# Optimization experiments

Measured on AMD Instinct MI355X. Metric: run time of the kernel, lower is better.

Reference implementation:

```python
"""Hybrid diffusion / flow-matching backbone layer over latent tokens with an un-noised context prefix.

Inputs:  x (BATCH, SEQ, D_MODEL) noisy latent tokens (flattened grid, row = t // GRID_W, col = t % GRID_W),
         c (BATCH, D_MODEL) conditioning vector, ctx (BATCH, CTX_LEN, D_MODEL) context tokens,
         c_ctx (D_MODEL,) learned constant conditioning for context tokens, plus all layer weights.
Output:  (BATCH, SEQ, D_MODEL) final-RMSNormed latent stream.

Per layer: adaLN-modulated RMSNorm -> single combined input projection feeding two parallel token mixers
(A: bidirectional chunked gated DeltaNet with centred short conv, row-major order;
 B: bidirectional chunked HGRN2 with state expansion, column-major order)
-> per-branch projection to D_MODEL, per-channel sigmoid gates, sum, one output projection -> gated residual;
adaLN-modulated RMSNorm -> PEER product-key expert retrieval FFN -> gated residual. Final RMSNorm.
Context tokens use the same weights, are modulated by c_ctx and read only context; each latent scan
starts from the final context state of its own direction.
"""
import math
import jax, jax.numpy as jnp
from jax import lax

D_MODEL = 1024
BATCH = 4
SEQ = 8192
DEPTH = 1

CTX_LEN = 256
GRID_W = 64
CHUNK = 64
EPS = 1e-6
A_HEADS = 8
A_DK = 128
A_DV = 128
A_CONV = 3
B_HEADS = 8
B_DK = 128
B_DV = 128
P_HEADS = 8
P_NKEYS = 128
P_EXPERTS = P_NKEYS * P_NKEYS
P_TOPK = 16
P_DQ = 128
P_BLOCK = 128

A_QKV = A_HEADS * (2 * A_DK + A_DV)
A_GATE = A_HEADS * A_DV
A_AB = 4 * A_HEADS
B_QK = B_HEADS * B_DK
B_V = B_HEADS * B_DV
MERGE_G = 2 * D_MODEL
SPLIT_IDX = (A_QKV,
             A_QKV + A_GATE,
             A_QKV + A_GATE + A_AB,
             A_QKV + A_GATE + A_AB + B_QK,
             A_QKV + A_GATE + A_AB + 3 * B_QK,
             A_QKV + A_GATE + A_AB + 3 * B_QK + B_V,
             A_QKV + A_GATE + A_AB + 3 * B_QK + 2 * B_V)
N_IN = A_QKV + A_GATE + A_AB + 3 * B_QK + 2 * B_V + MERGE_G


def _rmsnorm(x, w):
    xf = x.astype(jnp.float32)
    y = xf * lax.rsqrt(jnp.mean(xf * xf, axis=-1, keepdims=True) + EPS)
    return (y * w.astype(jnp.float32)).astype(x.dtype)


def _l2norm(x):
    return x * lax.rsqrt(jnp.sum(x * x, axis=-1, keepdims=True) + EPS)


def _modulate(xn, shift, scale):
    return xn * (1 + scale) + shift


def _heads(x, n_heads):
    b, l, _ = x.shape
    return x.reshape(b, l, n_heads, -1).transpose(0, 2, 1, 3)


def _unheads(x):
    b, h, l, d = x.shape
    return x.transpose(0, 2, 1, 3).reshape(b, l, h * d)


def _flip(t):
    return jnp.flip(t, axis=2)


def _short_conv(x, w):
    pad = w.shape[0] // 2
    return lax.conv_general_dilated(x, w[:, None, :].astype(x.dtype), window_strides=(1,),
                                    padding=[(pad, pad)], dimension_numbers=('NWC', 'WIO', 'NWC'),
                                    feature_group_count=x.shape[-1])


def _gdn_chunked(q, k, v, g, beta, s0):
    b, h, L, _ = q.shape
    dv = v.shape[-1]
    n = L // CHUNK
    q, k, v = (t.reshape(b, h, n, CHUNK, -1) for t in (q, k, v))
    g, beta = (t.reshape(b, h, n, CHUNK) for t in (g, beta))
    gc = jnp.cumsum(g, axis=-1)
    incl = jnp.tril(jnp.ones((CHUNK, CHUNK), bool))
    strict = jnp.tril(jnp.ones((CHUNK, CHUNK), bool), -1)
    diff = gc[..., :, None] - gc[..., None, :]
    decay = jnp.where(incl, jnp.exp(jnp.where(incl, diff, 0.0)), 0.0)
    kb = k * beta[..., None]
    m = jnp.where(strict, jnp.einsum('bhnid,bhnjd->bhnij', kb, k) * decay, 0.0)
    a = m + jnp.eye(CHUNK, dtype=m.dtype)
    rhs = jnp.concatenate([v * beta[..., None], kb * jnp.exp(gc)[..., None]], axis=-1)
    sol = lax.linalg.triangular_solve(a, rhs, left_side=True, lower=True, unit_diagonal=True)
    u, w = sol[..., :dv], sol[..., dv:]
    qk = jnp.einsum('bhnid,bhnjd->bhnij', q, k) * decay
    q_dec = q * jnp.exp(gc)[..., None]
    k_dec = k * jnp.exp(gc[..., -1:] - gc)[..., None]
    tot = jnp.exp(gc[..., -1])

    def step(S, xs):
        u_c, w_c, qd_c, kd_c, qk_c, tot_c = xs
        v_new = u_c - jnp.einsum('bhcd,bhdv->bhcv', w_c, S)
        o_c = jnp.einsum('bhcd,bhdv->bhcv', qd_c, S) + jnp.einsum('bhij,bhjv->bhiv', qk_c, v_new)
        S = tot_c[..., None, None] * S + jnp.einsum('bhcd,bhcv->bhdv', kd_c, v_new)
        return S, o_c

    xs = tuple(jnp.moveaxis(t, 2, 0) for t in (u, w, q_dec, k_dec, qk, tot))
    s_fin, o = lax.scan(step, s0, xs)
    return jnp.moveaxis(o, 0, 2).reshape(b, h, L, dv), s_fin


def _gla_chunked(q, k, v, logf, s0):
    b, h, L, _ = q.shape
    dv = v.shape[-1]
    n = L // CHUNK
    q, k, v, logf = (t.reshape(b, h, n, CHUNK, -1) for t in (q, k, v, logf))
    bc = jnp.cumsum(logf, axis=3)
    ref = bc[..., CHUNK // 2:CHUNK // 2 + 1, :]
    incl = jnp.tril(jnp.ones((CHUNK, CHUNK), bool))
    scores = jnp.einsum('bhnid,bhnjd->bhnij', q * jnp.exp(bc - ref), k * jnp.exp(ref - bc))
    scores = jnp.where(incl, scores, 0.0)
    o_intra = jnp.einsum('bhnij,bhnjv->bhniv', scores, v)
    q_dec = q * jnp.exp(bc)
    k_dec = k * jnp.exp(bc[..., -1:, :] - bc)
    tot = jnp.exp(bc[..., -1, :])

    def step(S, xs):
        qd_c, kd_c, v_c, tot_c = xs
        o_c = jnp.einsum('bhcd,bhdv->bhcv', qd_c, S)
        S = tot_c[..., :, None] * S + jnp.einsum('bhcd,bhcv->bhdv', kd_c, v_c)
        return S, o_c

    xs = tuple(jnp.moveaxis(t, 2, 0) for t in (q_dec, k_dec, v, tot))
    s_fin, o_inter = lax.scan(step, s0, xs)
    o = o_intra + jnp.moveaxis(o_inter, 0, 2)
    return o.reshape(b, h, L, dv), s_fin


def _gdn_branch(qkv, gate, ab, conv_w, a_log, dt_bias, norm_w, s0):
    f32 = jnp.float32
    dtype = qkv.dtype
    b, L, _ = qkv.shape
    qkv = jax.nn.silu(_short_conv(qkv, conv_w)).astype(f32)
    q, k, v = jnp.split(qkv, [A_HEADS * A_DK, 2 * A_HEADS * A_DK], axis=-1)
    q = _l2norm(_heads(q, A_HEADS)) * (A_DK ** -0.5)
    k = _l2norm(_heads(k, A_HEADS))
    v = _heads(v, A_HEADS)
    ab = ab.astype(f32).reshape(b, L, 4, A_HEADS).transpose(0, 2, 3, 1)
    g = -jnp.exp(a_log.astype(f32))[None, :, :, None] * jax.nn.softplus(
        ab[:, :2] + dt_bias.astype(f32)[None, :, :, None])
    beta = jax.nn.sigmoid(ab[:, 2:])
    o_f, s_f = _gdn_chunked(q, k, v, g[:, 0], beta[:, 0], s0[0])
    o_b, s_b = _gdn_chunked(_flip(q), _flip(k), _flip(v), _flip(g[:, 1]), _flip(beta[:, 1]), s0[1])
    o = o_f + _flip(o_b)
    o = _rmsnorm(o, norm_w) * jax.nn.silu(_heads(gate.astype(f32), A_HEADS))
    return _unheads(o).astype(dtype), (s_f, s_b)


def _hgrn2_branch(q, f2, i, gate, lb, norm_w, s0):
    f32 = jnp.float32
    dtype = q.dtype
    q = _heads(jax.nn.silu(q.astype(f32)), B_HEADS) * (B_DK ** -0.5)
    v = _heads(i.astype(f32), B_HEADS)
    lb = lb.astype(f32)

    def forget(fx):
        f = lb + (1 - lb) * jax.nn.sigmoid(fx)
        return _heads(jnp.log(f), B_HEADS), _heads(1 - f, B_HEADS)

    ff, fb = jnp.split(f2.astype(f32), 2, axis=-1)
    logf_f, k_f = forget(ff)
    logf_b, k_b = forget(fb)
    o_f, s_f = _gla_chunked(q, k_f, v, logf_f, s0[0])
    o_b, s_b = _gla_chunked(_flip(q), _flip(k_b), _flip(v), _flip(logf_b), s0[1])
    o = o_f + _flip(o_b)
    o = _rmsnorm(o, norm_w) * jax.nn.silu(_heads(gate.astype(f32), B_HEADS))
    return _unheads(o).astype(dtype), (s_f, s_b)


def _token_mixers(h, hc, need_ctx, w_in, conv_w, a_log, dt_bias, gdn_norm_w, lb, hg_norm_w, w_pa, w_pb, w_o):
    b, s, _ = h.shape
    rows = s // GRID_W
    qkv, ga, ab, qb, fb2, ib, gb, mg = jnp.split(h @ w_in, SPLIT_IDX, axis=-1)
    qkv_c, ga_c, ab_c, qb_c, fb2_c, ib_c, gb_c, mg_c = jnp.split(hc @ w_in, SPLIT_IDX, axis=-1)
    za = jnp.zeros((b, A_HEADS, A_DK, A_DV), jnp.float32)
    zb = jnp.zeros((b, B_HEADS, B_DK, B_DV), jnp.float32)
    oa_c, sa = _gdn_branch(qkv_c, ga_c, ab_c, conv_w, a_log, dt_bias, gdn_norm_w, (za, za))
    oa, _ = _gdn_branch(qkv, ga, ab, conv_w, a_log, dt_bias, gdn_norm_w, sa)
    to_col = lambda t: t.reshape(b, rows, GRID_W, -1).transpose(0, 2, 1, 3).reshape(b, s, -1)
    from_col = lambda t: t.reshape(b, GRID_W, rows, -1).transpose(0, 2, 1, 3).reshape(b, s, -1)
    ob_c, sb = _hgrn2_branch(qb_c, fb2_c, ib_c, gb_c, lb, hg_norm_w, (zb, zb))
    ob, _ = _hgrn2_branch(to_col(qb), to_col(fb2), to_col(ib), to_col(gb), lb, hg_norm_w, sb)
    ob = from_col(ob)

    def merge(o_a, o_b, gates):
        g_a, g_b = jnp.split(jax.nn.sigmoid(gates), 2, axis=-1)
        return (g_a * (o_a @ w_pa) + g_b * (o_b @ w_pb)) @ w_o

    mix = merge(oa, ob, mg)
    mix_c = merge(oa_c, ob_c, mg_c) if need_ctx else None
    return mix, mix_c


def _peer(h, w_query, sub_keys, expert_u, expert_v):
    b, s, d = h.shape
    n_tok = b * s
    t = h.reshape(n_tok, d)
    q = (t @ w_query).reshape(n_tok, P_HEADS, 2, P_DQ)
    sc = jnp.einsum('thcd,hckd->thck', q, sub_keys)
    s1, i1 = lax.top_k(sc[:, :, 0], P_TOPK)
    s2, i2 = lax.top_k(sc[:, :, 1], P_TOPK)
    cand = (s1[..., :, None] + s2[..., None, :]).reshape(n_tok, P_HEADS, P_TOPK * P_TOPK)
    top_s, top_i = lax.top_k(cand, P_TOPK)
    e1 = jnp.take_along_axis(i1, top_i // P_TOPK, axis=-1)
    e2 = jnp.take_along_axis(i2, top_i % P_TOPK, axis=-1)
    nb = n_tok // P_BLOCK
    experts = (e1 * P_NKEYS + e2).reshape(nb, P_BLOCK, P_HEADS * P_TOPK)
    gates = jax.nn.softmax(top_s.astype(jnp.float32), axis=-1).astype(h.dtype)
    gates = gates.reshape(nb, P_BLOCK, P_HEADS * P_TOPK)

    def block(args):
        tb, eb, gb = args
        act = jax.nn.gelu(jnp.einsum('td,tkd->tk', tb, expert_u[eb]), approximate=False) * gb
        return jnp.einsum('tk,tkd->td', act, expert_v[eb])

    y = lax.map(block, (t.reshape(nb, P_BLOCK, d), experts, gates))
    return y.reshape(b, s, d)


def setup_inputs(seed: int = 0) -> dict:
    key = jax.random.key(seed)
    ks = jax.random.split(key, 24)
    f32 = jnp.float32
    nrm = lambda k, shape, scale: jax.random.normal(k, shape, f32) * scale
    dt = jnp.exp(jax.random.uniform(ks[10], (DEPTH, 2, A_HEADS), f32, math.log(1e-3), math.log(1e-1)))
    return {
        'x': nrm(ks[0], (BATCH, SEQ, D_MODEL), 1.0),
        'c': nrm(ks[1], (BATCH, D_MODEL), 1.0),
        'ctx': nrm(ks[2], (BATCH, CTX_LEN, D_MODEL), 1.0),
        'c_ctx': nrm(ks[3], (D_MODEL,), 1.0),
        'w_ada': nrm(ks[4], (DEPTH, D_MODEL, 6 * D_MODEL), 0.5 * D_MODEL ** -0.5),
        'b_ada': nrm(ks[5], (DEPTH, 6 * D_MODEL), 0.02),
        'norm1_w': 1.0 + nrm(ks[6], (DEPTH, D_MODEL), 0.02),
        'w_in': nrm(ks[7], (DEPTH, D_MODEL, N_IN), D_MODEL ** -0.5),
        'conv_w': nrm(ks[8], (DEPTH, A_CONV, A_QKV), A_CONV ** -0.5),
        'a_log': jnp.log(jax.random.uniform(ks[9], (DEPTH, 2, A_HEADS), f32, 1.0, 16.0)),
        'dt_bias': dt + jnp.log(-jnp.expm1(-dt)),
        'gdn_norm_w': 1.0 + nrm(ks[11], (DEPTH, A_DV), 0.02),
        'lb_logits': nrm(ks[12], (DEPTH + 1, B_HEADS * B_DK), 0.1),
        'hg_norm_w': 1.0 + nrm(ks[13], (DEPTH, B_DV), 0.02),
        'w_pa': nrm(ks[14], (DEPTH, A_HEADS * A_DV, D_MODEL), (A_HEADS * A_DV) ** -0.5),
        'w_pb': nrm(ks[15], (DEPTH, B_HEADS * B_DV, D_MODEL), (B_HEADS * B_DV) ** -0.5),
        'w_o': nrm(ks[16], (DEPTH, D_MODEL, D_MODEL), D_MODEL ** -0.5),
        'norm2_w': 1.0 + nrm(ks[17], (DEPTH, D_MODEL), 0.02),
        'w_query': nrm(ks[18], (DEPTH, D_MODEL, P_HEADS * 2 * P_DQ), D_MODEL ** -0.5),
        'sub_keys': nrm(ks[19], (DEPTH, P_HEADS, 2, P_NKEYS, P_DQ), P_DQ ** -0.5),
        'expert_u': nrm(ks[20], (DEPTH, P_EXPERTS, D_MODEL), D_MODEL ** -0.5),
        'expert_v': nrm(ks[21], (DEPTH, P_EXPERTS, D_MODEL), D_MODEL ** -0.5),
        'final_norm_w': 1.0 + nrm(ks[22], (D_MODEL,), 0.02),
    }


def reference(x, c, ctx, c_ctx, w_ada, b_ada, norm1_w, w_in, conv_w, a_log, dt_bias, gdn_norm_w,
              lb_logits, hg_norm_w, w_pa, w_pb, w_o, norm2_w, w_query, sub_keys, expert_u, expert_v,
              final_norm_w):
    lb_all = jnp.cumsum(jax.nn.softmax(lb_logits.astype(jnp.float32), axis=0), axis=0)
    xc = ctx
    for l in range(DEPTH):
        last = l == DEPTH - 1
        mod = jax.nn.silu(c) @ w_ada[l] + b_ada[l]
        mod_c = jax.nn.silu(c_ctx) @ w_ada[l] + b_ada[l]
        sh1, sc1, g1, sh2, sc2, g2 = jnp.split(mod[:, None, :], 6, axis=-1)
        sh1c, sc1c, g1c, sh2c, sc2c, g2c = jnp.split(mod_c, 6, axis=-1)
        h = _modulate(_rmsnorm(x, norm1_w[l]), sh1, sc1)
        hc = _modulate(_rmsnorm(xc, norm1_w[l]), sh1c, sc1c)
        mix, mix_c = _token_mixers(h, hc, not last, w_in[l], conv_w[l], a_log[l], dt_bias[l], gdn_norm_w[l],
                                   lb_all[l], hg_norm_w[l], w_pa[l], w_pb[l], w_o[l])
        x = x + g1 * mix
        x = x + g2 * _peer(_modulate(_rmsnorm(x, norm2_w[l]), sh2, sc2),
                           w_query[l], sub_keys[l], expert_u[l], expert_v[l])
        if not last:
            xc = xc + g1c * mix_c
            xc = xc + g2c * _peer(_modulate(_rmsnorm(xc, norm2_w[l]), sh2c, sc2c),
                                  w_query[l], sub_keys[l], expert_u[l], expert_v[l])
    return _rmsnorm(x, final_norm_w)
```

## Files before the change

kernel.hip:

```cpp
#include <hip/hip_runtime.h>
#include <cstdio>
#include <cstdint>

#define GAS __attribute__((address_space(1)))
#define LAS __attribute__((address_space(3)))
typedef unsigned short bf16;
typedef unsigned v4u __attribute__((ext_vector_type(4)));
typedef unsigned v2u __attribute__((ext_vector_type(2)));
typedef float f32x4 __attribute__((ext_vector_type(4)));
typedef short bf16x8 __attribute__((ext_vector_type(8)));
typedef GAS unsigned gu32;
#define RLX_AGENT __ATOMIC_RELAXED, __HIP_MEMORY_SCOPE_AGENT
#define LDS_WAIT() asm volatile("s_waitcnt lgkmcnt(0)" ::: "memory")
#define VM_WAIT() asm volatile("s_waitcnt vmcnt(0)" ::: "memory")
typedef __bf16 hwbf2_t __attribute__((ext_vector_type(2)));
typedef float hwf2_t __attribute__((ext_vector_type(2)));
__device__ __forceinline__ unsigned f2bf(float f) { return (unsigned)__builtin_bit_cast(unsigned short, (__bf16)f); }
__device__ __forceinline__ unsigned pk2(float lo, float hi) { const hwf2_t v = {lo, hi}; return __builtin_bit_cast(unsigned, __builtin_convertvector(v, hwbf2_t)); }
__device__ __forceinline__ float bf2f(unsigned short b) { return __builtin_bit_cast(float, (unsigned)b << 16); }
__device__ __forceinline__ float bflo(unsigned w) { return __builtin_bit_cast(float, w << 16); }
__device__ __forceinline__ float bfhi(unsigned w) { return __builtin_bit_cast(float, w & 0xffff0000u); }
__device__ __forceinline__ float sigmoidf_(float x) { return __builtin_amdgcn_rcpf(1.f + __builtin_amdgcn_exp2f(x * -1.44269504089f)); }
__device__ __forceinline__ float siluf_(float x) { return x * __builtin_amdgcn_rcpf(1.f + __builtin_amdgcn_exp2f(x * -1.44269504089f)); }
__device__ __forceinline__ float softplusf_(float x) { return x > 20.f ? x : __builtin_amdgcn_logf(1.f + __builtin_amdgcn_exp2f(x * 1.44269504089f)) * 0.69314718056f; }
__device__ __forceinline__ float wave_sum(float v) {
#pragma unroll
    for (int o = 1; o < 64; o <<= 1) v += __shfl_xor(v, o);
    return v;
}
namespace pg8 {
#define PG8_LAS __attribute__((address_space(3)))
typedef unsigned short bf16_t;
typedef short bf16x8 __attribute__((ext_vector_type(8)));
typedef float f32x4 __attribute__((ext_vector_type(4)));
typedef unsigned u32x4 __attribute__((ext_vector_type(4)));
constexpr int BM = 256, BK = 64, HALF = 128, HTB = HALF * BK * 2  , STAGE_BYTES = 8 * HTB, NXCD = 8, WGM = 8;

__host__ __device__ __forceinline__ int lds_byte(int r, int c) { const int st = (r >> 4) * 2 + (c >> 5), rr = r & 15, cc = c & 31, ob = rr * 64 + cc * 2; return st * 1024 + (ob ^ (((ob >> 9) & 1) << 5)); }
__host__ __device__ __forceinline__ void stage_rc(int b, int& R, int& C) { const int st = b / 1024, sb = b % 1024, swz = sb ^ (((sb >> 9) & 1) << 5); R = (st >> 1) * 16 + swz / 64; C = (st & 1) * 32 + (swz % 64) / 2; }
__host__ __device__ __forceinline__ int perm32(int rho) { const int n = rho >> 4, i = rho & 15; return 8 * (i >> 2) + 4 * n + (i & 3); }

struct Unit { int pm, pn; };
struct Gemm { const bf16_t* A; const bf16_t* Bt; int M, N, K; };

struct StaticOrder {
    int nM, nN, nwg, G, c;
    __host__ __device__ void init(int M, int N, int G_, int c_) { nM = M / BM; nN = N / BM; nwg = nM * nN; G = G_; c = c_; }
    __host__ __device__ bool next(int i, Unit& u) const {
        const long L = (long)i * G + c; if (L >= nwg) return false;
        int wgid = (int)L; { const int q = nwg / NXCD, r = nwg % NXCD, xcd = wgid % NXCD, off = wgid / NXCD; wgid = (xcd < r ? xcd * (q + 1) : r * (q + 1) + (xcd - r) * q) + off; }
        const int nig = WGM * nN, gid = wgid / nig, fm = gid * WGM, gsz = (nM - fm) < WGM ? (nM - fm) : WGM;
        u.pm = fm + ((wgid % nig) % gsz); u.pn = (wgid % nig) / gsz; return true;
    }
    __device__ __forceinline__ void a_ready(const Unit&) const {}
    __device__ __forceinline__ void done(const Unit&) const {}
};

__device__ __forceinline__ unsigned cvt_pk_bf16(float lo, float hi) { unsigned r; asm volatile("v_cvt_pk_bf16_f32 %0, %1, %2" : "=v"(r) : "v"(lo), "v"(hi)); return r; }
typedef float f32x2 __attribute__((ext_vector_type(2)));
template <class Epi, class Sched, bool ALIGN_EPI = false, bool SP2 = false>
__device__ __forceinline__ void gemm_phase(PG8_LAS unsigned char* lds, const Gemm g, const Sched& S, const Epi& E) {
    int tid_ = threadIdx.x; asm volatile("" : "+v"(tid_));
    const int tid = tid_, wid = __builtin_amdgcn_readfirstlane(tid >> 6), lane = tid & 63, wr = wid >> 2, wc = wid & 3, fr = lane & 15, fq = lane >> 4;
    const int K = g.K, nt = K / BK;
    unsigned voffA[2], voffB[2];
#pragma unroll
    for (int i = 0; i < 2; ++i) { int R, C; stage_rc(tid * 16 + i * 8192, R, C); const int Rb = Epi::PERM ? ((R & ~31) + perm32(R & 31)) : R;
        voffA[i] = (unsigned)(R * K + C) * 2u; voffB[i] = (unsigned)(Rb * K + C) * 2u; }
    const size_t kstep = (size_t)(BK * 2);
    const size_t hstep = (size_t)HALF * K * 2;
    const size_t tstep = 2 * hstep;
    const unsigned ldsw = (unsigned)wid * 1024u;
    const int aoff = lds_byte(wr * 64 + fr, fq * 8), boff = lds_byte(wc * 32 + fr, fq * 8);
#define PG8_SA(b, h) (((b) * 2 + (h)) * HTB)
#define PG8_SB(b, h) ((4 + (b) * 2 + (h)) * HTB)
#define PG8_STAGE(bufoff, gbase, voff) do { _Pragma("unroll") for (int _i = 0; _i < 2; ++_i) \
        __builtin_amdgcn_global_load_lds((const unsigned*)((const char*)(gbase) + (voff)[_i]), (PG8_LAS unsigned*)(lds + (bufoff) + ldsw + _i * 8192), 16, 0, 0); } while (0)
#define PG8_LDA(dst, b, h) do { _Pragma("unroll") for (int m = 0; m < 4; ++m) _Pragma("unroll") for (int k = 0; k < 2; ++k) dst[m][k] = *(const PG8_LAS bf16x8*)(lds + PG8_SA(b, h) + aoff + m * 2048 + k * 1024); } while (0)
#define PG8_LDB(dst, b, h) do { _Pragma("unroll") for (int n = 0; n < 2; ++n) _Pragma("unroll") for (int k = 0; k < 2; ++k) dst[n][k] = *(const PG8_LAS bf16x8*)(lds + PG8_SB(b, h) + boff + n * 2048 + k * 1024); } while (0)
#define PG8_MMA(ai, bj, At, Bt) do { __builtin_amdgcn_s_setprio(1); _Pragma("unroll") for (int m = 0; m < 4; ++m) _Pragma("unroll") for (int n = 0; n < 2; ++n) _Pragma("unroll") for (int k = 0; k < 2; ++k) \
        acc[ai][bj][m][n] = __builtin_amdgcn_mfma_f32_16x16x32_bf16(Bt[n][k], At[m][k], acc[ai][bj][m][n], 0, 0, 0); __builtin_amdgcn_s_setprio(0); } while (0)
#define PG8_WAIT_V(n) asm volatile("s_waitcnt vmcnt(" #n ")" ::: "memory")
#define PG8_WAIT_L(n) asm volatile("s_waitcnt lgkmcnt(" #n ")" ::: "memory")
#define PG8_BAR __builtin_amdgcn_s_barrier()
#define PG8_SCHED __builtin_amdgcn_sched_barrier(0)
    Unit cur, nxt; int ui = 0;
    if (!S.next(0, cur)) return;
    f32x4 acc[2][2][4][2];
#pragma unroll
    for (int a = 0; a < 2; ++a)
#pragma unroll
        for (int b = 0; b < 2; ++b)
#pragma unroll
            for (int m = 0; m < 4; ++m)
#pragma unroll
                for (int n = 0; n < 2; ++n) acc[a][b][m][n] = (f32x4){0.f, 0.f, 0.f, 0.f};
    bf16x8 At[4][2], B0[2][2], B1[2][2];
    const char* cA = (const char*)g.A + (size_t)cur.pm * tstep; const char* cB = (const char*)g.Bt + (size_t)cur.pn * tstep;
    S.a_ready(cur);
    if constexpr (SP2) {
        PG8_STAGE(PG8_SB(0, 0), cB, voffB); PG8_STAGE(PG8_SB(0, 1), cB + hstep, voffB); PG8_STAGE(PG8_SA(0, 0), cA, voffA); PG8_STAGE(PG8_SA(0, 1), cA + hstep, voffA);
        if (wr == 1) PG8_BAR;
        PG8_WAIT_V(2); PG8_BAR;
        PG8_STAGE(PG8_SB(1, 0), cB + kstep, voffB); PG8_STAGE(PG8_SA(1, 0), cA + kstep, voffA); PG8_STAGE(PG8_SB(1, 1), cB + hstep + kstep, voffB);
        PG8_WAIT_V(6); PG8_BAR;
    } else {
        PG8_STAGE(PG8_SB(0, 0), cB, voffB); PG8_STAGE(PG8_SA(0, 0), cA, voffA); PG8_STAGE(PG8_SB(0, 1), cB + hstep, voffB); PG8_STAGE(PG8_SA(0, 1), cA + hstep, voffA);
        if (wr == 1) PG8_BAR;
        PG8_WAIT_V(4); PG8_BAR;
        PG8_STAGE(PG8_SB(1, 0), cB + kstep, voffB); PG8_STAGE(PG8_SA(1, 0), cA + kstep, voffA); PG8_STAGE(PG8_SB(1, 1), cB + hstep + kstep, voffB);
        PG8_WAIT_V(6); PG8_BAR;
    }
    for (;;) {
        const bool has_next = S.next(ui + 1, nxt);
        const char* nA = has_next ? (const char*)g.A + (size_t)nxt.pm * tstep : cA; const char* nB = has_next ? (const char*)g.Bt + (size_t)nxt.pn * tstep : cB;
        for (int t = 0; t < nt; t += 2) {
            const bool last = (t == nt - 2);
            if constexpr (Epi::MIDK) { if (t == nt / 2) E.midk(acc, cur, wr, wc, fr, fq); }
            const char* a1 = cA + (size_t)(t + 1) * kstep;
            const char* a2 = last ? nA : cA + (size_t)(t + 2) * kstep; const char* b2 = last ? nB : cB + (size_t)(t + 2) * kstep;
            const char* a3 = a2 + kstep; const char* b3 = b2 + kstep;
            if (last && has_next) S.a_ready(nxt);
            if constexpr (SP2) {
            PG8_LDB(B0, 0, 0); PG8_LDB(B1, 0, 1); PG8_SCHED; PG8_LDA(At, 0, 0); PG8_STAGE(PG8_SA(1, 1), a1 + hstep, voffA);
            PG8_WAIT_V(8); PG8_WAIT_L(0); PG8_BAR; PG8_MMA(0, 0, At, B0); PG8_MMA(0, 1, At, B1); PG8_BAR; PG8_SCHED;
            PG8_LDA(At, 0, 1); PG8_STAGE(PG8_SB(0, 0), b2, voffB); PG8_STAGE(PG8_SB(0, 1), b2 + hstep, voffB); PG8_STAGE(PG8_SA(0, 0), a2, voffA);
            PG8_WAIT_V(8); PG8_WAIT_L(0); PG8_BAR; PG8_MMA(1, 0, At, B0); PG8_MMA(1, 1, At, B1); PG8_BAR; PG8_SCHED;
            PG8_LDB(B0, 1, 0); PG8_LDB(B1, 1, 1); PG8_SCHED; PG8_LDA(At, 1, 0); PG8_STAGE(PG8_SA(0, 1), a2 + hstep, voffA);
            PG8_WAIT_V(8); PG8_WAIT_L(0); PG8_BAR; PG8_MMA(0, 0, At, B0); PG8_MMA(0, 1, At, B1); PG8_BAR; PG8_SCHED;
            PG8_LDA(At, 1, 1); PG8_STAGE(PG8_SB(1, 0), b3, voffB); PG8_STAGE(PG8_SB(1, 1), b3 + hstep, voffB); PG8_STAGE(PG8_SA(1, 0), a3, voffA);
            PG8_WAIT_V(8); PG8_WAIT_L(0); PG8_BAR; PG8_MMA(1, 0, At, B0); PG8_MMA(1, 1, At, B1); PG8_BAR; PG8_SCHED;
            } else {
            PG8_LDB(B0, 0, 0); PG8_SCHED; PG8_LDA(At, 0, 0); PG8_STAGE(PG8_SA(1, 1), a1 + hstep, voffA);
            PG8_WAIT_L(8); PG8_BAR; PG8_WAIT_L(0); PG8_MMA(0, 0, At, B0); PG8_BAR; PG8_SCHED;
            PG8_LDB(B1, 0, 1); PG8_STAGE(PG8_SB(0, 0), b2, voffB);
            PG8_BAR; PG8_WAIT_L(0); PG8_MMA(0, 1, At, B1); PG8_BAR;
            PG8_LDA(At, 0, 1); PG8_STAGE(PG8_SA(0, 0), a2, voffA);
            PG8_BAR; PG8_WAIT_L(0); PG8_MMA(1, 0, At, B0); PG8_BAR; PG8_SCHED;
            PG8_STAGE(PG8_SB(0, 1), b2 + hstep, voffB);
            PG8_WAIT_V(6); PG8_BAR; PG8_MMA(1, 1, At, B1); PG8_BAR;
            PG8_LDB(B0, 1, 0); PG8_SCHED; PG8_LDA(At, 1, 0); PG8_STAGE(PG8_SA(0, 1), a2 + hstep, voffA);
            PG8_WAIT_L(8); PG8_BAR; PG8_WAIT_L(0); PG8_MMA(0, 0, At, B0); PG8_BAR; PG8_SCHED;
            PG8_LDB(B1, 1, 1); PG8_STAGE(PG8_SB(1, 0), b3, voffB);
            PG8_BAR; PG8_WAIT_L(0); PG8_MMA(0, 1, At, B1); PG8_BAR;
            PG8_LDA(At, 1, 1); PG8_STAGE(PG8_SA(1, 0), a3, voffA);
            PG8_BAR; PG8_WAIT_L(0); PG8_MMA(1, 0, At, B0); PG8_BAR; PG8_SCHED;
            PG8_STAGE(PG8_SB(1, 1), b3 + hstep, voffB);
            PG8_WAIT_V(6); PG8_BAR; PG8_MMA(1, 1, At, B1); PG8_BAR;
            }
        }
        if constexpr (ALIGN_EPI) { if (wr == 0) PG8_BAR; }
        if constexpr (!Epi::AFTER_DRAIN) { E(acc, cur, wr, wc, fr, fq); S.done(cur); }
        if (!has_next) break;
#pragma unroll
        for (int a = 0; a < 2; ++a)
#pragma unroll
            for (int b = 0; b < 2; ++b)
#pragma unroll
                for (int m = 0; m < 4; ++m)
#pragma unroll
                    for (int n = 0; n < 2; ++n) acc[a][b][m][n] = (f32x4){0.f, 0.f, 0.f, 0.f};
        cur = nxt; cA = nA; cB = nB; ++ui;
        if constexpr (ALIGN_EPI) { if (wr == 1) PG8_BAR; }
    }
    PG8_WAIT_V(0);
    if constexpr (!ALIGN_EPI) { if (wr == 0) PG8_BAR; }
    PG8_BAR;
    if constexpr (Epi::AFTER_DRAIN) { E.fused(acc, cur, wr, wc, fr, fq, lds, wid, lane); S.done(cur); }
#undef PG8_SA
#undef PG8_SB
#undef PG8_STAGE
#undef PG8_LDA
#undef PG8_LDB
#undef PG8_MMA
#undef PG8_WAIT_V
#undef PG8_WAIT_L
#undef PG8_BAR
#undef PG8_SCHED
}
}
#define XB_TMO      128
#define XB_XCNT(j)  (256  + 64 * (j))
#define XB_XSUB(j)  (1280 + 64 * (j))
#define XB_XGEN(j)  (2304 + 64 * (j))
#define XB_TOP      3328
#define XB_TOPGEN   3392
#define XCD_BAR_WORDS 3456
#define XB_SPIN_CAP (1u << 22)

__device__ __forceinline__ unsigned xb_ld(unsigned* p)              { return __hip_atomic_load(p, __ATOMIC_RELAXED, __HIP_MEMORY_SCOPE_AGENT); }
__device__ __forceinline__ unsigned xb_add(unsigned* p, unsigned v) { return __hip_atomic_fetch_add(p, v, __ATOMIC_RELAXED, __HIP_MEMORY_SCOPE_AGENT); }
__device__ __forceinline__ unsigned xb_xcc_id() { return (unsigned)__builtin_amdgcn_s_getreg((3 << 11) | 20) & 0xFu; }
#define XB_SPIN(cond, bar) do { unsigned _sp = 0; while (cond) { __builtin_amdgcn_s_sleep(1); \
    if ((++_sp & 255u) == 0u) { if (xb_ld(&(bar)[XB_TMO])) break; if (_sp > XB_SPIN_CAP) { atomicAdd(&(bar)[XB_TMO], 1u); break; } } } } while (0)

struct XcdBarrier {
    unsigned* bar; unsigned x;
    volatile LAS unsigned* st;
};

__device__ __forceinline__ XcdBarrier xcd_barrier_post(unsigned* bar, volatile LAS unsigned* st) {
    XcdBarrier b; b.bar = bar; b.x = xb_xcc_id(); b.st = st;
    if (threadIdx.x == 0) (void)xb_add(&bar[XB_XCNT(b.x)], 1u);
    return b;
}
__device__ __forceinline__ void xcd_barrier_complete(unsigned* bar, unsigned x, unsigned& nloc, unsigned& nx) {
    const unsigned G = gridDim.x * gridDim.y * gridDim.z;
    unsigned sum, cnt, mine, sp = 0u;
    for (;;) {
        sum = 0u; cnt = 0u; mine = 0u;
#pragma unroll
        for (unsigned j = 0; j < 16; ++j) { const unsigned c = xb_ld(&bar[XB_XCNT(j)]); sum += c; cnt += (c > 0u) ? 1u : 0u; mine = (j == x) ? c : mine; }
        if (sum == G) break;
        __builtin_amdgcn_s_sleep(1);
        if ((++sp & 255u) == 0u) { if (xb_ld(&bar[XB_TMO])) break; if (sp > XB_SPIN_CAP) { atomicAdd(&bar[XB_TMO], 1u); break; } }
    }
    nloc = mine > 0u ? mine : 1u; nx = cnt > 0u ? cnt : 1u;
}

__device__ __forceinline__ void xcd_barrier(const XcdBarrier& b) {
    asm volatile("s_waitcnt vmcnt(0)" ::: "memory");
    __syncthreads();
    if (threadIdx.x == 0) {
        unsigned* bar = b.bar;
        __builtin_amdgcn_s_waitcnt(0);
        unsigned nloc = b.st[0], nx = b.st[1];
        if (nloc == 0u) { xcd_barrier_complete(bar, b.x, nloc, nx); b.st[0] = nloc; b.st[1] = nx; }
        const unsigned old = xb_add(&bar[XB_XSUB(b.x)], 1u);
        const unsigned gen = old / nloc;
        if (old + 1u == (gen + 1u) * nloc) {
            __builtin_amdgcn_fence(__ATOMIC_RELEASE, "agent");
            asm volatile("s_waitcnt vmcnt(0)" ::: "memory");
            const unsigned og = xb_add(&bar[XB_TOP], 1u);
            const unsigned tg = og / nx;
            if (og + 1u == (tg + 1u) * nx) xb_add(&bar[XB_TOPGEN], 1u);
            else XB_SPIN(xb_ld(&bar[XB_TOPGEN]) == tg, bar);
            __builtin_amdgcn_fence(__ATOMIC_ACQUIRE, "agent");
            xb_add(&bar[XB_XGEN(b.x)], 1u);
            asm volatile("s_waitcnt vmcnt(0)" ::: "memory");
        } else {
            XB_SPIN(xb_ld(&bar[XB_XGEN(b.x)]) == gen, bar);
            __builtin_amdgcn_fence(__ATOMIC_ACQUIRE, "agent");
            asm volatile("s_waitcnt vmcnt(0)" ::: "memory");
        }
    }
    __syncthreads();
}
constexpr int NWAVES = 8, NT = 512;
constexpr int D = 1024, NB = 4, SEQ = 8192, CTX = 256;
constexpr int NCTX = NB * CTX;
constexpr int NLAT = NB * SEQ;
constexpr int NROW = NCTX + NLAT;
constexpr int NIN = 11296;
constexpr float EPS = 1e-6f;
constexpr float QSCALE = 0.08838834764831845f;
constexpr int C_QKV = 0, C_GA = 3072, C_AB = 4096, C_QB = 4128, C_GB = 8224, C_MG = 9248;
constexpr int NA = 3328;
constexpr int NPEER = 128;

constexpr size_t MiB = 1u << 20;
constexpr size_t WS_CTL = 0, CTL_ZERO_BYTES = 65536;
constexpr size_t WS_MOD = 65536, WS_LB = 196608, WS_SKB = 262144;
constexpr size_t WS_WTA = 1 * MiB, WS_WTB = 8 * MiB, WS_WTC = 16 * MiB, WS_WTPA = 24 * MiB, WS_WTPB = 26 * MiB, WS_WTO = 28 * MiB, WS_WTQ = 30 * MiB;
constexpr size_t WS_H = 34 * MiB;
constexpr size_t WS_AB = 100 * MiB;
constexpr size_t WS_R1 = 105 * MiB;
constexpr size_t WS_OB = 369 * MiB;
constexpr size_t WS_QKVC = 303 * MiB;
constexpr size_t WS_WTF = 16 * MiB;
__host__ __device__ constexpr size_t ws_eux(int x) { return x < 7 ? (size_t)(1 + 2 * x) * MiB : (size_t)509 * MiB; }
constexpr size_t WS_EV6 = 497 * MiB;
constexpr size_t WS_ESC = 15 * MiB;
constexpr size_t WS_GCB = 501 * MiB;
constexpr size_t WS_END = 511 * MiB;
constexpr int CW_BAR = 1024;

constexpr int RING_BYTES = 131072;
constexpr int LDS_BYTES = 147456;
constexpr int MISC_OFF = LDS_BYTES - 256;

__device__ __forceinline__ const float* late_arg(int i) {
    const __attribute__((address_space(4))) char* kp = (const __attribute__((address_space(4))) char*)__builtin_amdgcn_kernarg_segment_ptr();
    asm volatile("" : "+s"(kp));
    return (const float*)*(const GAS float* const __attribute__((address_space(4)))*)(kp + 8 * i);
}
struct Frame {
    LAS unsigned char* lds;
    int tid, lane, wave, G;
    const float *x, *c, *ctx, *c_ctx, *w_ada, *b_ada, *norm1_w, *w_in, *conv_w, *a_log, *dt_bias, *gdn_norm_w, *lb_logits, *hg_norm_w, *w_pa, *w_pb, *w_o, *norm2_w, *w_query,
        *sub_keys, *expert_u, *expert_v, *final_norm_w;
    float* out; unsigned char* ws;
};

namespace pg8 {
struct EpiStore {
    static constexpr bool PERM = true, AFTER_DRAIN = false, MIDK = false;
    bf16_t* O; int ldc;
    __device__ __forceinline__ void operator()(const f32x4 (&acc)[2][2][4][2], const Unit& u, int wr, int wc, int fr, int fq) const {
        asm volatile("" : "+v"(fr), "+v"(fq));
        const int row0 = u.pm * BM + wr * 64 + fr, col0 = u.pn * BM + wc * 32 + 8 * fq;
#pragma unroll
        for (int ai = 0; ai < 2; ++ai)
#pragma unroll
            for (int m = 0; m < 4; ++m) { bf16_t* rowp = O + (size_t)(row0 + ai * HALF + m * 16) * ldc + col0;
#pragma unroll
                for (int bj = 0; bj < 2; ++bj) { const f32x4 v0 = acc[ai][bj][m][0], v1 = acc[ai][bj][m][1];
                    u32x4 w; w.x = cvt_pk_bf16(v0[0], v0[1]); w.y = cvt_pk_bf16(v0[2], v0[3]); w.z = cvt_pk_bf16(v1[0], v1[1]); w.w = cvt_pk_bf16(v1[2], v1[3]);
                    *(u32x4*)(rowp + bj * HALF) = w; } }
    }
};
struct EpiScoreT {
    static constexpr bool PERM = true, AFTER_DRAIN = false, MIDK = false;
    unsigned short* O;
    __device__ __forceinline__ void operator()(const f32x4 (&acc)[2][2][4][2], const Unit& u, int wr, int wc, int fr, int fq) const {
        asm volatile("" : "+v"(fr), "+v"(fq));
#pragma unroll
        for (int ai = 0; ai < 2; ++ai) {
            const int tb = u.pm * 4 + ai * 2 + wr;
#pragma unroll
            for (int bj = 0; bj < 2; ++bj) {
                unsigned short* bp = O + ((size_t)(tb * 8 + u.pn) * 2 + bj) * 8192 + (wc * 32 + 8 * fq) * 64 + 4 * fr;
#pragma unroll
                for (int n = 0; n < 2; ++n)
#pragma unroll
                    for (int i = 0; i < 4; ++i) {
                        const unsigned lo = (unsigned)__builtin_bit_cast(unsigned short, (_Float16)acc[ai][bj][0][n][i]) | ((unsigned)__builtin_bit_cast(unsigned short, (_Float16)acc[ai][bj][1][n][i]) << 16);
                        const unsigned hi = (unsigned)__builtin_bit_cast(unsigned short, (_Float16)acc[ai][bj][2][n][i]) | ((unsigned)__builtin_bit_cast(unsigned short, (_Float16)acc[ai][bj][3][n][i]) << 16);
                        *(v2u*)(bp + (4 * n + i) * 64) = (v2u){lo, hi}; }
            }
        }
    }
};
struct EpiB {
    static constexpr bool PERM = true, AFTER_DRAIN = false, MIDK = false;
    bf16_t* O; const float* LB;
    __device__ __forceinline__ void operator()(const f32x4 (&acc)[2][2][4][2], const Unit& u, int wr, int wc, int fr, int fq) const {
        asm volatile("" : "+v"(fr), "+v"(fq));
        const int row0 = u.pm * BM + wr * 64 + fr, col0 = u.pn * BM + wc * 32 + 8 * fq;
        const int kind = u.pn < 4 ? 0 : (u.pn < 12 ? 1 : 2);
#pragma unroll
        for (int bj = 0; bj < 2; ++bj) {
            float lb[8];
#pragma unroll
            for (int e = 0; e < 8; ++e) lb[e] = kind == 1 ? LB[(col0 + bj * HALF + e) & 1023] : 0.f;
#pragma unroll
            for (int ai = 0; ai < 2; ++ai)
#pragma unroll
                for (int m = 0; m < 4; ++m) {
                    const int r = row0 + ai * HALF + m * 16; int b, p;
                    if (r < 1024) { b = r >> 8; p = r & 255; } else { const int rr = r - 1024, t = rr & 8191; b = rr >> 13; p = 256 + (t & 63) * 128 + (t >> 6); }
                    const int hh = (u.pn & 3) * 2 + bj, part = u.pn >> 2;
                    bf16_t* rowp = O + ((((size_t)(b * 8 + hh) * 8448 + p) * 4 + part) * 128 + wc * 32 + 8 * fq);
                    float v[8];
#pragma unroll
                    for (int e = 0; e < 4; ++e) { v[e] = acc[ai][bj][m][0][e]; v[4 + e] = acc[ai][bj][m][1][e]; }
                    if (kind == 0) {
#pragma unroll
                        for (int e = 0; e < 8; ++e) v[e] = siluf_(v[e]) * 0.08838834764831845f;
                    } else if (kind == 1) {
#pragma unroll
                        for (int e = 0; e < 8; ++e) v[e] = __builtin_amdgcn_logf(lb[e] + (1.f - lb[e]) * sigmoidf_(v[e]));
                    }
                    u32x4 w; w.x = cvt_pk_bf16(v[0], v[1]); w.y = cvt_pk_bf16(v[2], v[3]); w.z = cvt_pk_bf16(v[4], v[5]); w.w = cvt_pk_bf16(v[6], v[7]);
                    *(u32x4*)rowp = w; }
        }
    }
};
struct EpiC {
    static constexpr bool PERM = true, AFTER_DRAIN = false, MIDK = false;
    bf16_t* G; const bf16_t* OA; bf16_t* OAN; bf16_t* OB; const float* wa; const float* wb; PG8_LAS float* P;
    __device__ __forceinline__ void operator()(const f32x4 (&acc)[2][2][4][2], const Unit& u, int wr, int wc, int fr, int fq) const {
        asm volatile("" : "+v"(fr), "+v"(fq));
        const int row0 = u.pm * BM + wr * 64 + fr;
        if (u.pn >= 8) {
            const int col0 = (u.pn - 8) * BM + wc * 32 + 8 * fq;
#pragma unroll
            for (int ai = 0; ai < 2; ++ai)
#pragma unroll
                for (int m = 0; m < 4; ++m) { bf16_t* rowp = G + (size_t)(row0 + ai * HALF + m * 16) * 2048 + col0;
#pragma unroll
                    for (int bj = 0; bj < 2; ++bj) { const f32x4 v0 = acc[ai][bj][m][0], v1 = acc[ai][bj][m][1];
                        u32x4 w; w.x = cvt_pk_bf16(v0[0], v0[1]); w.y = cvt_pk_bf16(v0[2], v0[3]); w.z = cvt_pk_bf16(v1[0], v1[1]); w.w = cvt_pk_bf16(v1[2], v1[3]);
                        *(u32x4*)(rowp + bj * HALF) = w; } }
            return;
        }
        const bool isB = (u.pn >> 2) != 0; const float* nw = isB ? wb : wa;
        const int col0 = (u.pn & 3) * BM + wc * 32 + 8 * fq;
        const unsigned BWD = 32768u * 1024u;
        const bf16_t* SRC = isB ? (const bf16_t*)OB : OA;
        const unsigned sb0 = isB ? (unsigned)(2 * (u.pn & 3)) * (8192u * 128u) + wc * 32u + 8u * fq : (unsigned)((2 * (u.pn & 3)) * 4 + wc) * (32768u * 32u) + 8u * fq;
        const unsigned sbj = isB ? 8192u * 128u : 4u * 32768u * 32u;
#pragma unroll
        for (int am = 0; am < 4; ++am) { const int ai = am >> 1, mh = am & 1;
            u32x4 f[2][2], b[2][2];
#pragma unroll
            for (int mm = 0; mm < 2; ++mm) { const unsigned grow = (unsigned)(u.pm * BM + ai * HALF + wr * 64 + (2 * mh + mm) * 16 + fr);
                const unsigned tt = grow & 8191u, rofs = isB ? ((grow >> 13) * (8u * 8192u) + (tt & 63u) * 128u + (tt >> 6)) * 128u : grow * 32u;
#pragma unroll
                for (int bj = 0; bj < 2; ++bj) { const bf16_t* sp = SRC + (sb0 + bj * sbj + rofs); f[mm][bj] = *(const u32x4*)sp; b[mm][bj] = *(const u32x4*)(sp + BWD); } }
#pragma unroll
            for (int mm = 0; mm < 2; ++mm) { const int rl = ai * HALF + wr * 64 + (2 * mh + mm) * 16 + fr;
#pragma unroll
                for (int bj = 0; bj < 2; ++bj) { float ss = 0.f;
#pragma unroll
                    for (int e = 0; e < 4; ++e) { const float x0 = bflo(f[mm][bj][e]) + bflo(b[mm][bj][e]), x1 = bfhi(f[mm][bj][e]) + bfhi(b[mm][bj][e]); ss += x0 * x0 + x1 * x1; }
                    ss += __shfl_xor(ss, 16); ss += __shfl_xor(ss, 32);
                    if (fq == 0) P[(rl * 2 + bj) * 4 + wc] = ss; } }
            asm volatile("" ::: "memory");
        }
        asm volatile("s_waitcnt lgkmcnt(0)" ::: "memory"); __builtin_amdgcn_s_barrier(); asm volatile("" ::: "memory");
#pragma unroll
        for (int am = 0; am < 4; ++am) { const int ai = am >> 1, mh = am & 1;
            u32x4 f[2][2], b[2][2];
#pragma unroll
            for (int mm = 0; mm < 2; ++mm) { const unsigned grow = (unsigned)(u.pm * BM + ai * HALF + wr * 64 + (2 * mh + mm) * 16 + fr);
                const unsigned tt = grow & 8191u, rofs = isB ? ((grow >> 13) * (8u * 8192u) + (tt & 63u) * 128u + (tt >> 6)) * 128u : grow * 32u;
#pragma unroll
                for (int bj = 0; bj < 2; ++bj) { const bf16_t* sp = SRC + (sb0 + bj * sbj + rofs); f[mm][bj] = *(const u32x4*)sp; b[mm][bj] = *(const u32x4*)(sp + BWD); } }
            const f32x4 wlo = *(const f32x4*)(nw + wc * 32 + 8 * fq), whi = *(const f32x4*)(nw + wc * 32 + 8 * fq + 4);
            const float w8[8] = {wlo[0], wlo[1], wlo[2], wlo[3], whi[0], whi[1], whi[2], whi[3]};
#pragma unroll
            for (int mm = 0; mm < 2; ++mm) { const int m = 2 * mh + mm, rl = ai * HALF + wr * 64 + m * 16 + fr; const unsigned grow = (unsigned)(u.pm * BM + rl);
#pragma unroll
                for (int bj = 0; bj < 2; ++bj) {
                    bf16_t* dp = OAN + (grow * 2048u + (isB ? 1024u : 0u) + col0 + bj * HALF);
                    const f32x4 pp = *(const PG8_LAS f32x4*)(P + (rl * 2 + bj) * 4);
                    const float r = rsqrtf(((pp[0] + pp[1]) + (pp[2] + pp[3])) * (1.f / 128.f) + 1e-6f);
                    const f32x4 g0 = acc[ai][bj][m][0], g1 = acc[ai][bj][m][1];
                    float y[8];
#pragma unroll
                    for (int e = 0; e < 4; ++e) { const float gl = e < 2 ? g0[2 * e] : g1[2 * e - 4], gh = e < 2 ? g0[2 * e + 1] : g1[2 * e - 3];
                        y[2 * e] = (bflo(f[mm][bj][e]) + bflo(b[mm][bj][e])) * r * w8[2 * e] * siluf_(gl); y[2 * e + 1] = (bfhi(f[mm][bj][e]) + bfhi(b[mm][bj][e])) * r * w8[2 * e + 1] * siluf_(gh); }
                    u32x4 w; w.x = cvt_pk_bf16(y[0], y[1]); w.y = cvt_pk_bf16(y[2], y[3]); w.z = cvt_pk_bf16(y[4], y[5]); w.w = cvt_pk_bf16(y[6], y[7]);
                    *(u32x4*)dp = w; } }
            asm volatile("" ::: "memory");
        }
    }
};
struct EpiA {
    static constexpr bool PERM = true, AFTER_DRAIN = false, MIDK = false;
    bf16_t* O; float* AB; const float* a_log; const float* dt_bias;
    __device__ __forceinline__ void operator()(const f32x4 (&acc)[2][2][4][2], const Unit& u, int wr, int wc, int fr, int fq) const {
        asm volatile("" : "+v"(fr), "+v"(fq));
        const int row0 = u.pm * BM + wr * 64 + fr;
        if (u.pn < 12) {
            const int col0 = u.pn * BM + wc * 32 + 8 * fq;
#pragma unroll
            for (int ai = 0; ai < 2; ++ai)
#pragma unroll
                for (int m = 0; m < 4; ++m) { bf16_t* rowp = O + (size_t)(row0 + ai * HALF + m * 16) * 3072 + col0;
#pragma unroll
                    for (int bj = 0; bj < 2; ++bj) { const f32x4 v0 = acc[ai][bj][m][0], v1 = acc[ai][bj][m][1];
                        u32x4 w; w.x = cvt_pk_bf16(v0[0], v0[1]); w.y = cvt_pk_bf16(v0[2], v0[3]); w.z = cvt_pk_bf16(v1[0], v1[1]); w.w = cvt_pk_bf16(v1[2], v1[3]);
                        *(u32x4*)(rowp + bj * HALF) = w; } }
        } else if (wc == 0) {
            float al[8], db[8];
#pragma unroll
            for (int hh = 0; hh < 8; ++hh) { al[hh] = fq < 2 ? __expf(a_log[fq * 8 + hh]) : 0.f; db[hh] = fq < 2 ? dt_bias[fq * 8 + hh] : 0.f; }
#pragma unroll
            for (int ai = 0; ai < 2; ++ai)
#pragma unroll
                for (int m = 0; m < 4; ++m) { float* rowp = AB + (size_t)(row0 + ai * HALF + m * 16) * 32 + 8 * fq;
#pragma unroll
                    for (int n = 0; n < 2; ++n) { const f32x4 v = acc[ai][0][m][n]; f32x4 o;
#pragma unroll
                        for (int i = 0; i < 4; ++i) o[i] = fq < 2 ? -al[4 * n + i] * softplusf_(v[i] + db[4 * n + i]) : sigmoidf_(v[i]);
                        *(f32x4*)(rowp + 4 * n) = o; } }
        }
    }
};
struct EpiGate {
    static constexpr bool PERM = true, AFTER_DRAIN = false, MIDK = false;
    bf16_t* O; const bf16_t* G; int goff; const bf16_t* ADD;
    __device__ __forceinline__ void operator()(const f32x4 (&acc)[2][2][4][2], const Unit& u, int wr, int wc, int fr, int fq) const {
        asm volatile("" : "+v"(fr), "+v"(fq));
        const int row0 = u.pm * BM + wr * 64 + fr, col0 = u.pn * BM + wc * 32 + 8 * fq;
#pragma unroll
        for (int ai = 0; ai < 2; ++ai) {
            u32x4 g[4][2], a[4][2];
#pragma unroll
            for (int m = 0; m < 4; ++m)
#pragma unroll
                for (int bj = 0; bj < 2; ++bj) { const size_t row = (size_t)(row0 + ai * HALF + m * 16); const int col = col0 + bj * HALF;
                    g[m][bj] = *(const u32x4*)(G + row * 2048 + goff + col);
                    a[m][bj] = ADD ? *(const u32x4*)(ADD + row * 1024 + col) : (u32x4){0u, 0u, 0u, 0u}; }
#pragma unroll
            for (int m = 0; m < 4; ++m)
#pragma unroll
                for (int bj = 0; bj < 2; ++bj) { const size_t row = (size_t)(row0 + ai * HALF + m * 16); const int col = col0 + bj * HALF;
                    const u32x4 gg = g[m][bj], aa = a[m][bj];
                    const f32x4 v0 = acc[ai][bj][m][0], v1 = acc[ai][bj][m][1];
                    float r[8];
                    r[0] = sigmoidf_(bflo(gg.x)) * v0[0] + bflo(aa.x); r[1] = sigmoidf_(bfhi(gg.x)) * v0[1] + bfhi(aa.x);
                    r[2] = sigmoidf_(bflo(gg.y)) * v0[2] + bflo(aa.y); r[3] = sigmoidf_(bfhi(gg.y)) * v0[3] + bfhi(aa.y);
                    r[4] = sigmoidf_(bflo(gg.z)) * v1[0] + bflo(aa.z); r[5] = sigmoidf_(bfhi(gg.z)) * v1[1] + bfhi(aa.z);
                    r[6] = sigmoidf_(bflo(gg.w)) * v1[2] + bflo(aa.w); r[7] = sigmoidf_(bfhi(gg.w)) * v1[3] + bfhi(aa.w);
                    u32x4 w; w.x = cvt_pk_bf16(r[0], r[1]); w.y = cvt_pk_bf16(r[2], r[3]); w.z = cvt_pk_bf16(r[4], r[5]); w.w = cvt_pk_bf16(r[6], r[7]);
                    *(u32x4*)(O + row * 1024 + col) = w; }
            asm volatile("" ::: "memory");
        }
    }
};
struct EpiResid {
    static constexpr bool PERM = true, AFTER_DRAIN = false, MIDK = false;
    bf16_t* O; const float* X; const float* MOD;
    __device__ __forceinline__ void operator()(const f32x4 (&acc)[2][2][4][2], const Unit& u, int wr, int wc, int fr, int fq) const {
        asm volatile("" : "+v"(fr), "+v"(fq));
        const int row0 = u.pm * BM + wr * 64 + fr, col0 = u.pn * BM + wc * 32 + 8 * fq;
        const float* g1 = MOD + (size_t)((u.pm * BM) >> 13) * 6144 + 2048;
        f32x4 gv[2][2];
#pragma unroll
        for (int bj = 0; bj < 2; ++bj) { gv[bj][0] = *(const f32x4*)(g1 + col0 + bj * HALF); gv[bj][1] = *(const f32x4*)(g1 + col0 + bj * HALF + 4); }
#pragma unroll
        for (int ai = 0; ai < 2; ++ai)
#pragma unroll
            for (int mh = 0; mh < 2; ++mh) {
                f32x4 xv[2][2][2];
#pragma unroll
                for (int mm = 0; mm < 2; ++mm)
#pragma unroll
                    for (int bj = 0; bj < 2; ++bj) { const size_t off = (size_t)(row0 + ai * HALF + (2 * mh + mm) * 16) * 1024 + col0 + bj * HALF;
                        xv[mm][bj][0] = *(const f32x4*)(X + off); xv[mm][bj][1] = *(const f32x4*)(X + off + 4); }
#pragma unroll
                for (int mm = 0; mm < 2; ++mm)
#pragma unroll
                    for (int bj = 0; bj < 2; ++bj) { const int m = 2 * mh + mm; const size_t off = (size_t)(row0 + ai * HALF + m * 16) * 1024 + col0 + bj * HALF;
                        const f32x4 y0 = xv[mm][bj][0] + gv[bj][0] * acc[ai][bj][m][0], y1 = xv[mm][bj][1] + gv[bj][1] * acc[ai][bj][m][1];
                        *(u32x4*)(O + off) = (u32x4){cvt_pk_bf16(y0[0], y0[1]), cvt_pk_bf16(y0[2], y0[3]), cvt_pk_bf16(y1[0], y1[1]), cvt_pk_bf16(y1[2], y1[3])}; }
                asm volatile("" ::: "memory");
            }
    }
};
struct EpiMerge {
    static constexpr bool PERM = true, AFTER_DRAIN = false, MIDK = true;
    bf16_t* O; const bf16_t* G;
    __device__ __forceinline__ void midk(f32x4 (&acc)[2][2][4][2], const Unit& u, int wr, int wc, int fr, int fq) const {
        asm volatile("" : "+v"(fr), "+v"(fq));
        const int row0 = u.pm * BM + wr * 64 + fr, col0 = u.pn * BM + wc * 32 + 8 * fq;
#pragma unroll
        for (int ai = 0; ai < 2; ++ai) {
            u32x4 ga[4][2], gb[4][2];
#pragma unroll
            for (int m = 0; m < 4; ++m)
#pragma unroll
                for (int bj = 0; bj < 2; ++bj) { const bf16_t* gp = G + (size_t)(row0 + ai * HALF + m * 16) * 2048 + col0 + bj * HALF; ga[m][bj] = *(const u32x4*)gp; gb[m][bj] = *(const u32x4*)(gp + 1024); }
#pragma unroll
            for (int m = 0; m < 4; ++m)
#pragma unroll
                for (int bj = 0; bj < 2; ++bj)
#pragma unroll
                    for (int e = 0; e < 4; ++e) {
                        const float ea0 = __builtin_amdgcn_exp2f(bflo(ga[m][bj][e]) * -1.44269504089f), ea1 = __builtin_amdgcn_exp2f(bfhi(ga[m][bj][e]) * -1.44269504089f);
                        const float eb0 = __builtin_amdgcn_exp2f(fminf(bflo(gb[m][bj][e]) * -1.44269504089f, 60.f)), eb1 = __builtin_amdgcn_exp2f(fminf(bfhi(gb[m][bj][e]) * -1.44269504089f, 60.f));
                        const float r0 = (1.f + eb0) * __builtin_amdgcn_rcpf(1.f + ea0), r1 = (1.f + eb1) * __builtin_amdgcn_rcpf(1.f + ea1);
                        if (e < 2) { acc[ai][bj][m][0][2 * e] *= r0; acc[ai][bj][m][0][2 * e + 1] *= r1; } else { acc[ai][bj][m][1][2 * e - 4] *= r0; acc[ai][bj][m][1][2 * e - 3] *= r1; }
                    }
            asm volatile("" ::: "memory");
        }
    }
    __device__ __forceinline__ void operator()(const f32x4 (&acc)[2][2][4][2], const Unit& u, int wr, int wc, int fr, int fq) const {
        asm volatile("" : "+v"(fr), "+v"(fq));
        const int row0 = u.pm * BM + wr * 64 + fr, col0 = u.pn * BM + wc * 32 + 8 * fq;
#pragma unroll
        for (int ai = 0; ai < 2; ++ai) {
            u32x4 g[4][2];
#pragma unroll
            for (int m = 0; m < 4; ++m)
#pragma unroll
                for (int bj = 0; bj < 2; ++bj) g[m][bj] = *(const u32x4*)(G + (size_t)(row0 + ai * HALF + m * 16) * 2048 + 1024 + col0 + bj * HALF);
#pragma unroll
            for (int m = 0; m < 4; ++m)
#pragma unroll
                for (int bj = 0; bj < 2; ++bj) { const u32x4 gg = g[m][bj]; const f32x4 v0 = acc[ai][bj][m][0], v1 = acc[ai][bj][m][1];
                    u32x4 w; w.x = cvt_pk_bf16(sigmoidf_(bflo(gg.x)) * v0[0], sigmoidf_(bfhi(gg.x)) * v0[1]); w.y = cvt_pk_bf16(sigmoidf_(bflo(gg.y)) * v0[2], sigmoidf_(bfhi(gg.y)) * v0[3]);
                    w.z = cvt_pk_bf16(sigmoidf_(bflo(gg.z)) * v1[0], sigmoidf_(bfhi(gg.z)) * v1[1]); w.w = cvt_pk_bf16(sigmoidf_(bflo(gg.w)) * v1[2], sigmoidf_(bfhi(gg.w)) * v1[3]);
                    *(u32x4*)(O + (size_t)(row0 + ai * HALF + m * 16) * 1024 + col0 + bj * HALF) = w; }
            asm volatile("" ::: "memory");
        }
    }
};
}

__device__ __forceinline__ void p0_transpose_item(const float* W, int pitch, int ncols, int K, bf16* WT, LAS float* scr, int item, int lane, int ldk = 0) {
    if (ldk == 0) ldk = K;
    const int nblk = ncols / 32, kb = item / nblk, nb = item % nblk, k0 = 64 * kb, n0 = 32 * nb;
#pragma unroll 8
    for (int i = 0; i < 32; ++i) { const int kk = 2 * i + (lane >> 5); scr[kk * 33 + (lane & 31)] = W[(size_t)(k0 + kk) * pitch + n0 + (lane & 31)]; }
    LDS_WAIT(); asm volatile("" ::: "memory");
    const int c = lane & 7;
#pragma unroll
    for (int j = 0; j < 4; ++j) { const int n = (lane >> 3) + 8 * j; const LAS float* s = scr + (8 * c) * 33 + n;
        v4u o; o.x = pk2(s[0 * 33], s[1 * 33]); o.y = pk2(s[2 * 33], s[3 * 33]); o.z = pk2(s[4 * 33], s[5 * 33]); o.w = pk2(s[6 * 33], s[7 * 33]);
        *(v4u*)(WT + (size_t)(n0 + n) * ldk + k0 + 8 * c) = o; }
    LDS_WAIT(); asm volatile("" ::: "memory");
}
__device__ __forceinline__ void p0_prologue(Frame& F) {
    {
        LAS float* sc = (LAS float*)F.lds;
        LAS float* red = (LAS float*)(F.lds + 32768);
        if ((int)blockIdx.x < 96) {
            for (int i = F.tid; i < 5120; i += NT) { const int r = i >> 10, k = i & 1023; const float v = r < 4 ? F.c[r * 1024 + k] : F.c_ctx[k]; sc[i] = siluf_(v); }
            __syncthreads();
            float* MOD = (float*)(F.ws + WS_MOD);
            for (int grp = blockIdx.x; grp < 96; grp += F.G) {
                const int col = grp * 64 + F.lane, ks = F.wave;
                float acc[5] = {0.f, 0.f, 0.f, 0.f, 0.f};
                for (int k = ks * 128; k < ks * 128 + 128; ++k) { const float w = F.w_ada[(size_t)k * 6144 + col];
#pragma unroll
                    for (int r = 0; r < 5; ++r) acc[r] = fmaf(sc[r * 1024 + k], w, acc[r]); }
#pragma unroll
                for (int r = 0; r < 5; ++r) red[(ks * 5 + r) * 64 + F.lane] = acc[r];
                __syncthreads();
                if (F.tid < 320) { const int r = F.tid >> 6; float s = 0.f;
#pragma unroll
                    for (int q = 0; q < 8; ++q) s += red[(q * 5 + r) * 64 + F.lane];
                    MOD[r * 6144 + col] = s + F.b_ada[col]; }
                __syncthreads();
            }
        }
        if (blockIdx.x == 96) { float* LB = (float*)(F.ws + WS_LB); for (int i = F.tid; i < 1024; i += NT) LB[i] = sigmoidf_(F.lb_logits[i] - F.lb_logits[1024 + i]); }
    }
    LAS float* scr = (LAS float*)(F.lds + 49152 + F.wave * 8448);
    const int gw = blockIdx.x * NWAVES + F.wave, NGW = F.G * NWAVES;
    bf16* WTA = (bf16*)(F.ws + WS_WTA); bf16* WTB = (bf16*)(F.ws + WS_WTB); bf16* WTC = (bf16*)(F.ws + WS_WTC);
    constexpr int I0 = 16 * 96, I1 = 16 * 1, I2 = 16 * 128, I3 = 16 * 32, I4 = 16 * 32, I5 = 16 * 64, I6 = 16 * 32, I7 = 16 * 32, I8 = 16 * 32, I9 = 16 * 64;
    constexpr int NITEMS = I0 + I1 + I2 + I3 + I4 + I5 + I6 + I7 + I8 + I9;
    for (int it = gw; it < I0 + I1 + I2; it += NGW) {
        int r = it;
        if (r < I0) { p0_transpose_item(F.w_in + C_QKV, NIN, 3072, D, WTA, scr, r, F.lane); continue; } r -= I0;
        if (r < I1) { p0_transpose_item(F.w_in + C_AB, NIN, 32, D, WTA + (size_t)3072 * D, scr, r, F.lane); continue; } r -= I1;
        p0_transpose_item(F.w_in + C_QB, NIN, 4096, D, WTB, scr, r, F.lane);
    }
    { v4u* z = (v4u*)(WTA + (size_t)3104 * D); for (int i = blockIdx.x * NT + F.tid; i < 28672; i += F.G * NT) z[i] = (v4u){0u, 0u, 0u, 0u}; }
}

__device__ __forceinline__ void norm_mod_row_bf16(const float* src, const float* w, const float* shift, const float* scale, bf16* dst, int lane) {
    const f32x4* xr = (const f32x4*)src + lane; f32x4 v[4]; float s = 0.f;
#pragma unroll
    for (int j = 0; j < 4; ++j) { v[j] = xr[64 * j]; s += (v[j].x * v[j].x + v[j].y * v[j].y) + (v[j].z * v[j].z + v[j].w * v[j].w); }
    const float r = rsqrtf(wave_sum(s) * (1.f / D) + EPS);
    unsigned long long* o8 = (unsigned long long*)dst + lane;
#pragma unroll
    for (int j = 0; j < 4; ++j) { const f32x4 ww = ((const f32x4*)w)[64 * j + lane], sh = ((const f32x4*)shift)[64 * j + lane], sc = ((const f32x4*)scale)[64 * j + lane];
        const f32x4 y = v[j] * r * ww * (sc + 1.f) + sh;
        o8[64 * j] = (unsigned long long)pk2(y.x, y.y) | ((unsigned long long)pk2(y.z, y.w) << 32); }
}
__device__ __forceinline__ void p1_h(Frame& F) {
    const int gw = blockIdx.x * NWAVES + F.wave, NGW = F.G * NWAVES;
    const float* MOD = (const float*)(F.ws + WS_MOD); bf16* H = (bf16*)(F.ws + WS_H);
    for (int r = gw; r < NROW; r += NGW) {
        const float* src; const float* md;
        if (r < NCTX) { src = F.ctx + (size_t)r * D; md = MOD + 4 * 6144; } else { src = F.x + (size_t)(r - NCTX) * D; md = MOD + (size_t)((r - NCTX) >> 13) * 6144; }
        norm_mod_row_bf16(src, F.norm1_w, md, md + 1024, H + (size_t)r * D, F.lane);
    }
}

typedef short s16x4 __attribute__((ext_vector_type(4)));
__device__ __forceinline__ bf16x8 ld_row(const LAS unsigned char* img, int pitch, int r0, int k0, int lane) {
    return *(const LAS bf16x8*)(img + (r0 + (lane & 15)) * pitch + (k0 + 8 * (lane >> 4)) * 2);
}
__device__ __forceinline__ bf16x8 ld_tr(const LAS unsigned char* img, int pitch, int k0, int n0, int lane) {
    const int g = lane >> 4, q = (lane >> 2) & 3, p = lane & 3;
    const LAS unsigned char* a0 = img + (k0 + 8 * g + q) * pitch + (n0 + 4 * p) * 2;
    const s16x4 lo = __builtin_amdgcn_ds_read_tr16_b64_v4i16((LAS s16x4*)a0);
    const s16x4 hi = __builtin_amdgcn_ds_read_tr16_b64_v4i16((LAS s16x4*)(a0 + 4 * pitch));
    bf16x8 r; r[0] = lo[0]; r[1] = lo[1]; r[2] = lo[2]; r[3] = lo[3]; r[4] = hi[0]; r[5] = hi[1]; r[6] = hi[2]; r[7] = hi[3];
    return r;
}
#define MFMA16(a, b, c) __builtin_amdgcn_mfma_f32_16x16x32_bf16((a), (b), (c), 0, 0, 0)


#define LDS_BARRIER() do { asm volatile("s_waitcnt lgkmcnt(0)" ::: "memory"); __builtin_amdgcn_s_barrier(); asm volatile("" ::: "memory"); } while (0)
__device__ __forceinline__ void p2b_gdn_prep(Frame& F) {
    const bf16* QKV = (const bf16*)(F.ws + WS_R1); bf16* QKVC = (bf16*)(F.ws + WS_QKVC); const float* conv_w = late_arg(8);
    const int gw = blockIdx.x * NWAVES + F.wave, NGW = F.G * NWAVES, lane = F.lane;
    for (int item = gw; item < (NROW / 64) * 6; item += NGW) {
        const int rb = item / 6, c6 = item - rb * 6, row0 = rb * 64, ch0 = c6 * 512 + lane * 8;
        int seg0, seg1;
        if (row0 < NCTX) { seg0 = row0 & ~(CTX - 1); seg1 = seg0 + CTX; } else { seg0 = NCTX + ((row0 - NCTX) & ~(SEQ - 1)); seg1 = seg0 + SEQ; }
        float cw[3][8];
#pragma unroll
        for (int j = 0; j < 3; ++j) { const f32x4 a = *(const f32x4*)(conv_w + j * 3072 + ch0), b = *(const f32x4*)(conv_w + j * 3072 + ch0 + 4);
            cw[j][0] = a.x; cw[j][1] = a.y; cw[j][2] = a.z; cw[j][3] = a.w; cw[j][4] = b.x; cw[j][5] = b.y; cw[j][6] = b.z; cw[j][7] = b.w; }
        const v4u zero4 = (v4u){0u, 0u, 0u, 0u};
        const float nscale = c6 < 2 ? QSCALE : 1.f;
        v4u win[10];
        win[0] = row0 > seg0 ? *(const v4u*)(QKV + (size_t)(row0 - 1) * 3072 + ch0) : zero4;
        win[1] = *(const v4u*)(QKV + (size_t)row0 * 3072 + ch0);
        for (int g = 0; g < 8; ++g) {
#pragma unroll
            for (int e = 0; e < 8; ++e) { const int row = row0 + 8 * g + e + 1; win[2 + e] = row < seg1 ? *(const v4u*)(QKV + (size_t)row * 3072 + ch0) : zero4; }
#pragma unroll
            for (int rr = 0; rr < 8; ++rr) {
                const int row = row0 + 8 * g + rr;
                const v4u prev = win[rr], cur = win[rr + 1], nxt = win[rr + 2];
                float y[8]; float ss = 0.f;
#pragma unroll
                for (int e = 0; e < 4; ++e) {
                    const unsigned pw = prev[e], cwd = cur[e], nw = nxt[e];
                    const float a0 = cw[0][2 * e] * bflo(pw) + cw[1][2 * e] * bflo(cwd) + cw[2][2 * e] * bflo(nw);
                    const float a1 = cw[0][2 * e + 1] * bfhi(pw) + cw[1][2 * e + 1] * bfhi(cwd) + cw[2][2 * e + 1] * bfhi(nw);
                    y[2 * e] = siluf_(a0); y[2 * e + 1] = siluf_(a1);
                    ss += y[2 * e] * y[2 * e] + y[2 * e + 1] * y[2 * e + 1];
                }
                float sc = 1.f;
                if (c6 < 4) {
                    ss += __shfl_xor(ss, 1); ss += __shfl_xor(ss, 2); ss += __shfl_xor(ss, 4); ss += __shfl_xor(ss, 8);
                    sc = rsqrtf(ss + EPS) * nscale;
                }
                v4u o; o.x = pk2(y[0] * sc, y[1] * sc); o.y = pk2(y[2] * sc, y[3] * sc); o.z = pk2(y[4] * sc, y[5] * sc); o.w = pk2(y[6] * sc, y[7] * sc);
                { int bb, tp; if (row < NCTX) { bb = row >> 8; tp = row & 255; } else { const int rr = row - NCTX; bb = rr >> 13; tp = 256 + (rr & 8191); }
                  const int part = ch0 >> 10, hd = (ch0 >> 7) & 7, cc = ch0 & 127;
                  *(v4u*)(QKVC + ((((size_t)(bb * 8 + hd) * 8448 + tp) * 3 + part) * 128 + cc)) = o; }
            }
            win[0] = win[8]; win[1] = win[9];
        }
    }
}

__device__ __forceinline__ size_t gdn_row(int b, int dir, int ci, int i) {
    const int seg = ci < 4 ? 0 : 1, cs = seg == 0 ? ci : ci - 4, nch = seg == 0 ? 4 : 128, lo = (dir == 0 ? cs : nch - 1 - cs) * 64;
    return (seg == 0 ? (size_t)b * CTX : (size_t)NCTX + (size_t)b * SEQ) + (dir == 0 ? lo + i : lo + 63 - i);
}
__device__ __forceinline__ int gdn_pos(int dir, int ci, int i) {
    const int seg = ci < 4 ? 0 : 1, cs = seg == 0 ? ci : ci - 4, nch = seg == 0 ? 4 : 128, lo = (dir == 0 ? cs : nch - 1 - cs) * 64;
    return seg * 256 + (dir == 0 ? lo + i : lo + 63 - i);
}
__device__ __forceinline__ void p3a_gdn_tw(Frame& F) {
    constexpr int PK = 272, PP = 144;
    constexpr int GRP_BYTES = 2 * 64 * PK + 3 * 64 * PP + 4096 + 512;
    const int tid = F.tid, lane = F.lane, w = F.wave, fr = lane & 15, fq = lane >> 4;
    const int g = w >> 2, wl = w & 3, tg = tid & 255;
    LAS unsigned char* base = F.lds + g * GRP_BYTES;
    LAS unsigned char* Kb = base;
    LAS unsigned char* KBG = Kb + 64 * PK;
    LAS unsigned char* Wn = Kb;
    LAS unsigned char* Mb = KBG + 64 * PK;
    LAS unsigned char* Tm = Mb + 64 * PP;
    LAS unsigned char* TMP = Tm + 64 * PP;
    LAS float* Md = (LAS float*)(TMP + 64 * PP);
    LAS float* gcs = Md + 1024;
    LAS float* bet = gcs + 64;
    const bf16* QKVC = (const bf16*)(F.ws + WS_QKVC); const float* AB = (const float*)(F.ws + WS_AB);
    unsigned char* TW = F.ws + WS_R1;
    const int li = tg >> 2, seg4 = tg & 3;
    __syncthreads();
    for (int i = tg; i < 64 * PP / 4; i += 256) ((LAS unsigned*)TMP)[i] = 0u;
    v4u k0, k1, k2, k3; float gi = 0.f, bi = 0.f;
#define TW_LOAD(cp_) do { const int ch_ = (cp_) / 132, ci_ = (cp_) - ch_ * 132, b_ = ch_ >> 4, h_ = (ch_ >> 1) & 7, dir_ = ch_ & 1; \
        { const bf16* rp_ = QKVC + (((size_t)(b_ * 8 + h_) * 8448 + gdn_pos(dir_, ci_, li)) * 3 + 1) * 128 + seg4 * 32; k0 = *(const v4u*)rp_; k1 = *(const v4u*)(rp_ + 8); k2 = *(const v4u*)(rp_ + 16); k3 = *(const v4u*)(rp_ + 24); } \
        if (wl == 0) { const size_t row_ = gdn_row(b_, dir_, ci_, lane); gi = AB[row_ * 32 + dir_ * 8 + h_]; bi = AB[row_ * 32 + 16 + dir_ * 8 + h_]; } } while (0)
    constexpr int NPAIR = 8448 / 2;
    if ((int)blockIdx.x < NPAIR) TW_LOAD(2 * (int)blockIdx.x + g);
    for (int pr = blockIdx.x; pr < NPAIR; pr += F.G) {
        const int cp = 2 * pr + g;
        if (wl == 0) {
            float x = gi;
#pragma unroll
            for (int o = 1; o < 64; o <<= 1) { const float y = __shfl_up(x, o); if (lane >= o) x += y; }
            gcs[lane] = x; bet[lane] = bi;
        }
        for (int i = tg; i < 64 * PP / 16; i += 256) ((LAS v4u*)Tm)[i] = (v4u){0u, 0u, 0u, 0u};
        __syncthreads();
        {
            const float fac = bet[li] * __expf(gcs[li]);
            const int o = li * PK + seg4 * 64;
            *(LAS v4u*)(Kb + o) = k0; *(LAS v4u*)(Kb + o + 16) = k1; *(LAS v4u*)(Kb + o + 32) = k2; *(LAS v4u*)(Kb + o + 48) = k3;
#define SC4(k_) ((v4u){pk2(bflo(k_.x) * fac, bfhi(k_.x) * fac), pk2(bflo(k_.y) * fac, bfhi(k_.y) * fac), pk2(bflo(k_.z) * fac, bfhi(k_.z) * fac), pk2(bflo(k_.w) * fac, bfhi(k_.w) * fac)})
            *(LAS v4u*)(KBG + o) = SC4(k0); *(LAS v4u*)(KBG + o + 16) = SC4(k1); *(LAS v4u*)(KBG + o + 32) = SC4(k2); *(LAS v4u*)(KBG + o + 48) = SC4(k3);
#undef SC4
        }
        __syncthreads();
        if (pr + F.G < NPAIR) TW_LOAD(2 * (pr + F.G) + g);
#pragma unroll
        for (int q = 0; q < 3; ++q) {
            const int tq = wl + 4 * q;
            if (tq < 10) {
                const int it = tq < 4 ? 3 : tq < 7 ? 2 : tq < 9 ? 1 : 0, jt = tq < 4 ? tq : tq < 7 ? tq - 4 : tq < 9 ? tq - 7 : 0;
                f32x4 accK = (f32x4){0.f, 0.f, 0.f, 0.f};
#pragma unroll
                for (int ks = 0; ks < 4; ++ks) accK = MFMA16(ld_row(Kb, PK, it * 16, ks * 32, lane), ld_row(Kb, PK, jt * 16, ks * 32, lane), accK);
                const float gj = gcs[jt * 16 + fr];
#pragma unroll
                for (int r = 0; r < 4; ++r) {
                    const int il = 4 * fq + r;
                    const float gr = gcs[it * 16 + il], br = bet[it * 16 + il];
                    const bool lower = jt < it || il > fr;
                    const float m = lower ? br * accK[r] * __expf(gr - gj) : 0.f;
                    *(LAS unsigned short*)(Mb + (it * 16 + il) * PP + (jt * 16 + fr) * 2) = (unsigned short)f2bf(m);
                    if (jt == it) Md[(it * 16 + il) * 16 + fr] = m;
                }
            }
        }
        __syncthreads();
        if (wl == 0) {
            const int bk = lane >> 4, c = lane & 15;
            float x[16];
#pragma unroll
            for (int r = 0; r < 16; ++r) x[r] = r == c ? 1.f : 0.f;
#pragma unroll
            for (int m = 0; m < 15; ++m) {
#pragma unroll
                for (int r = m + 1; r < 16; ++r) x[r] = fmaf(-Md[(bk * 16 + r) * 16 + m], x[m], x[r]);
            }
#pragma unroll
            for (int r = 0; r < 16; ++r) *(LAS unsigned short*)(Tm + (bk * 16 + r) * PP + (bk * 16 + c) * 2) = (unsigned short)f2bf(x[r]);
        }
        __syncthreads();
        if (wl < 2) {
            const int o32 = 32 * wl;
            const f32x4 acc = MFMA16(ld_row(Mb, PP, o32 + 16, o32, lane), ld_tr(Tm, PP, o32, o32, lane), ((f32x4){0.f, 0.f, 0.f, 0.f}));
#pragma unroll
            for (int r = 0; r < 4; ++r) *(LAS unsigned short*)(TMP + (o32 + 16 + 4 * fq + r) * PP + (o32 + fr) * 2) = (unsigned short)f2bf(acc[r]);
        }
        __syncthreads();
        if (wl < 2) {
            const int o32 = 32 * wl;
            const f32x4 acc = MFMA16(ld_row(Tm, PP, o32 + 16, o32, lane), ld_tr(TMP, PP, o32, o32, lane), ((f32x4){0.f, 0.f, 0.f, 0.f}));
#pragma unroll
            for (int r = 0; r < 4; ++r) *(LAS unsigned short*)(Tm + (o32 + 16 + 4 * fq + r) * PP + (o32 + fr) * 2) = (unsigned short)f2bf(-acc[r]);
        }
        __syncthreads();
        {
            const int yi = wl >> 1, yj = wl & 1;
            const f32x4 acc = MFMA16(ld_row(Mb, PP, 32 + 16 * yi, 0, lane), ld_tr(Tm, PP, 0, 16 * yj, lane), ((f32x4){0.f, 0.f, 0.f, 0.f}));
#pragma unroll
            for (int r = 0; r < 4; ++r) *(LAS unsigned short*)(TMP + (32 + 16 * yi + 4 * fq + r) * PP + (16 * yj + fr) * 2) = (unsigned short)f2bf(acc[r]);
        }
        __syncthreads();
        {
            const int yi = wl >> 1, yj = wl & 1;
            const f32x4 acc = MFMA16(ld_row(Tm, PP, 32 + 16 * yi, 32, lane), ld_tr(TMP, PP, 32, 16 * yj, lane), ((f32x4){0.f, 0.f, 0.f, 0.f}));
#pragma unroll
            for (int r = 0; r < 4; ++r) *(LAS unsigned short*)(Tm + (32 + 16 * yi + 4 * fq + r) * PP + (16 * yj + fr) * 2) = (unsigned short)f2bf(-acc[r]);
        }
        __syncthreads();
        {
            const int it = wl;
            bf16x8 at[2];
            at[0] = ld_row(Tm, PP, it * 16, 0, lane); at[1] = ld_row(Tm, PP, it * 16, 32, lane);
            const int nks = it >= 2 ? 2 : 1;
#pragma unroll
            for (int dt = 0; dt < 8; ++dt) {
                f32x4 acc = (f32x4){0.f, 0.f, 0.f, 0.f};
#pragma unroll
                for (int ks = 0; ks < 2; ++ks) if (ks < nks) acc = MFMA16(at[ks], ld_tr(KBG, PK, ks * 32, dt * 16, lane), acc);
#pragma unroll
                for (int r = 0; r < 4; ++r) *(LAS unsigned short*)(Wn + (it * 16 + 4 * fq + r) * PK + (dt * 16 + fr) * 2) = (unsigned short)f2bf(-acc[r]);
            }
        }
        __syncthreads();
        {
            if (tg < 128) ((float*)(F.ws + WS_GCB))[(size_t)cp * 128 + tg] = gcs[tg];
            unsigned char* dst = TW + (size_t)cp * 24576;
            *(v4u*)(dst + li * 128 + seg4 * 32) = *(const LAS v4u*)(Tm + li * PP + seg4 * 32);
            *(v4u*)(dst + li * 128 + seg4 * 32 + 16) = *(const LAS v4u*)(Tm + li * PP + seg4 * 32 + 16);
#pragma unroll
            for (int q = 0; q < 4; ++q) *(v4u*)(dst + 8192 + li * 256 + seg4 * 64 + 16 * q) = *(const LAS v4u*)(Wn + li * PK + seg4 * 64 + 16 * q);
        }
        __syncthreads();
    }
#undef TW_LOAD
}

struct GdnCtx { LAS unsigned char *Kb, *Qb, *Wn, *VB, *Tm, *QKd, *St, *Vt, *Vst; LAS float *gcs, *bet; const bf16* QKVC; const float* GCB; const unsigned char* TW; bf16* OA; bf16* JUNK;
                int lane, w, fr, fq, li, seg8, it, half, b, h, dir, sl, chain; };
struct GdnRegs { v4u q0, q1, k0, k1, t0, w0, w1; v2u vv; float gi, bi; };
__device__ __forceinline__ void gdn_load(const GdnCtx& C, GdnRegs& R, int ci) {
    const bf16* rp = C.QKVC + ((size_t)(C.b * 8 + C.h) * 8448 + gdn_pos(C.dir, ci, C.li)) * 384 + C.seg8 * 16;
    R.q0 = *(const v4u*)rp; R.q1 = *(const v4u*)(rp + 8); R.k0 = *(const v4u*)(rp + 128); R.k1 = *(const v4u*)(rp + 136);
    R.vv = *(const v2u*)(rp + 256 - C.seg8 * 16 + C.sl * 32 + C.seg8 * 4);
    const unsigned char* src = C.TW + (size_t)(C.chain * 132 + ci) * 24576;
    R.t0 = *(const v4u*)(src + C.li * 128 + C.seg8 * 16); R.w0 = *(const v4u*)(src + 8192 + C.li * 256 + C.seg8 * 32); R.w1 = *(const v4u*)(src + 8192 + C.li * 256 + C.seg8 * 32 + 16);
    { const float* gp = C.GCB + (size_t)(C.chain * 132 + ci) * 128; R.bi = gp[64 + C.li]; R.gi = gp[(C.w & 1) * 64 + C.lane]; }
}
__device__ __forceinline__ void gdn_chunk(const GdnCtx& C, GdnRegs& R, f32x4 (&Sacc)[2], int ci) {
    constexpr int PK = 272, PP = 144, PV = 80;
    const int lane = C.lane, w = C.w, fr = C.fr, fq = C.fq, li = C.li, seg8 = C.seg8, it = C.it, half = C.half;
    const int seg = ci < 4 ? 0 : 1, cs = seg == 0 ? ci : ci - 4, nch = seg == 0 ? 4 : 128, lo = (C.dir == 0 ? cs : nch - 1 - cs) * 64;
    if (w < 2) C.gcs[w * 64 + lane] = R.gi;
    {
        const int o = li * PK + seg8 * 32;
        *(LAS v4u*)(C.Qb + o) = R.q0; *(LAS v4u*)(C.Qb + o + 16) = R.q1;
        *(LAS v4u*)(C.Kb + o) = R.k0; *(LAS v4u*)(C.Kb + o + 16) = R.k1;
        *(LAS v4u*)(C.Wn + o) = R.w0; *(LAS v4u*)(C.Wn + o + 16) = R.w1;
        *(LAS v4u*)(C.Tm + li * PP + seg8 * 16) = R.t0;
        const float bti = R.bi;
        *(LAS v2u*)(C.VB + li * PV + seg8 * 8) = (v2u){pk2(bflo(R.vv.x) * bti, bfhi(R.vv.x) * bti), pk2(bflo(R.vv.y) * bti, bfhi(R.vv.y) * bti)};
    }
    LDS_BARRIER();
    gdn_load(C, R, ci + 2 < 132 ? ci + 2 : 131);
    f32x4 acc_o = (f32x4){0.f, 0.f, 0.f, 0.f}, acc_v = acc_o;
    {
        bf16x8 aq[4], kb[2][4], tm[2], vb[2], bs[4], wn[4];
        float gr[4], gj[2];
#pragma unroll
        for (int ks = 0; ks < 4; ++ks) aq[ks] = ld_row(C.Qb, PK, it * 16, ks * 32, lane);
#pragma unroll
        for (int jj = 0; jj < 2; ++jj)
#pragma unroll
            for (int ks = 0; ks < 4; ++ks) kb[jj][ks] = ld_row(C.Kb, PK, (2 * half + jj) * 16, ks * 32, lane);
#pragma unroll
        for (int ks = 0; ks < 2; ++ks) { tm[ks] = ld_row(C.Tm, PP, it * 16, ks * 32, lane); vb[ks] = ld_tr(C.VB, PV, ks * 32, half * 16, lane); }
#pragma unroll
        for (int ks = 0; ks < 4; ++ks) { bs[ks] = ld_row(C.St, PK, half * 16, ks * 32, lane); wn[ks] = ld_row(C.Wn, PK, it * 16, ks * 32, lane); }
#pragma unroll
        for (int r = 0; r < 4; ++r) gr[r] = C.gcs[it * 16 + 4 * fq + r];
        gj[0] = C.gcs[(2 * half) * 16 + fr]; gj[1] = C.gcs[(2 * half + 1) * 16 + fr];
        const float gl = C.gcs[63];
        __builtin_amdgcn_sched_barrier(0);
#pragma unroll
        for (int jj = 0; jj < 2; ++jj) {
            const int jt = 2 * half + jj;
            f32x4 accQ = (f32x4){0.f, 0.f, 0.f, 0.f};
            if (jt <= it) {
#pragma unroll
                for (int ks = 0; ks < 4; ++ks) accQ = MFMA16(aq[ks], kb[jj][ks], accQ);
            }
#pragma unroll
            for (int r = 0; r < 4; ++r) {
                const int il = 4 * fq + r;
                const bool lowereq = jt < it || (jt == it && il >= fr);
                const float qk = lowereq ? accQ[r] * __expf(gr[r] - gj[jj]) : 0.f;
                *(LAS unsigned short*)(C.QKd + (it * 16 + il) * PP + (jt * 16 + fr) * 2) = (unsigned short)f2bf(qk);
            }
        }
        const int nks = it >= 2 ? 2 : 1;
#pragma unroll
        for (int ks = 0; ks < 2; ++ks) if (ks < nks) acc_v = MFMA16(tm[ks], vb[ks], acc_v);
#pragma unroll
        for (int ks = 0; ks < 4; ++ks) { acc_v = MFMA16(wn[ks], bs[ks], acc_v); acc_o = MFMA16(aq[ks], bs[ks], acc_o); }
        float sv[4];
#pragma unroll
        for (int r = 0; r < 4; ++r) { acc_o[r] *= __expf(gr[r]); sv[r] = acc_v[r] * __expf(gl - gr[r]); }
        const int o = (half * 16 + fr) * PP + (it * 16 + 4 * fq) * 2;
        *(LAS v2u*)(C.Vt + o) = (v2u){pk2(acc_v[0], acc_v[1]), pk2(acc_v[2], acc_v[3])};
        *(LAS v2u*)(C.Vst + o) = (v2u){pk2(sv[0], sv[1]), pk2(sv[2], sv[3])};
    }
    LDS_BARRIER();
    {
        const int d0 = 16 * w;
        bf16x8 qd[2], vt[2], kt[2], vs[2][2];
#pragma unroll
        for (int ks = 0; ks < 2; ++ks) { qd[ks] = ld_row(C.QKd, PP, it * 16, ks * 32, lane); vt[ks] = ld_row(C.Vt, PP, half * 16, ks * 32, lane); kt[ks] = ld_tr(C.Kb, PK, ks * 32, d0, lane); }
#pragma unroll
        for (int ct = 0; ct < 2; ++ct)
#pragma unroll
            for (int ks = 0; ks < 2; ++ks) vs[ct][ks] = ld_row(C.Vst, PP, ct * 16, ks * 32, lane);
        const float egl = __expf(C.gcs[63]);
        __builtin_amdgcn_sched_barrier(0);
#pragma unroll
        for (int ks = 0; ks < 2; ++ks) if (2 * ks <= it) acc_o = MFMA16(qd[ks], vt[ks], acc_o);
        {
#pragma unroll
            for (int r = 0; r < 4; ++r) { const int i = it * 16 + 4 * fq + r, t = C.dir == 0 ? lo + i : lo + 63 - i;
                bf16* op = seg == 1 ? C.OA + ((((size_t)C.dir * 8 + C.h) * 4 + C.sl) * NLAT + (size_t)C.b * SEQ + t) * 32 + half * 16 + fr
                                    : C.JUNK + r;
                *op = (bf16)f2bf(acc_o[r]); }
        }
#pragma unroll
        for (int ct = 0; ct < 2; ++ct) {
#pragma unroll
            for (int r = 0; r < 4; ++r) Sacc[ct][r] *= egl;
#pragma unroll
            for (int ks = 0; ks < 2; ++ks) Sacc[ct] = MFMA16(kt[ks], vs[ct][ks], Sacc[ct]);
            *(LAS v2u*)(C.St + (ct * 16 + fr) * PK + (d0 + 4 * fq) * 2) = (v2u){pk2(Sacc[ct][0], Sacc[ct][1]), pk2(Sacc[ct][2], Sacc[ct][3])};
        }
    }
    LDS_BARRIER();
}
__device__ __forceinline__ void p3_gdn_chunk(Frame& F, bf16* OA) {
    constexpr int PK = 272, PP = 144, PV = 80;
    GdnCtx C;
    C.Kb = F.lds; C.Qb = C.Kb + 64 * PK; C.Wn = C.Qb + 64 * PK; C.VB = C.Wn + 64 * PK; C.Tm = C.VB + 64 * PV; C.QKd = C.Tm + 64 * PP; C.St = C.QKd + 64 * PP;
    C.Vt = C.St + 32 * PK; C.Vst = C.Vt + 32 * PP; C.gcs = (LAS float*)(C.Vst + 32 * PP); C.bet = C.gcs + 64;
    C.QKVC = (const bf16*)(F.ws + WS_QKVC); C.GCB = (const float*)(F.ws + WS_GCB); C.TW = F.ws + WS_R1; C.OA = OA; C.JUNK = (bf16*)(F.ws + WS_AB) + (blockIdx.x * NT + F.tid) * 8;
    C.lane = F.lane; C.w = F.wave; C.fr = F.lane & 15; C.fq = F.lane >> 4; C.li = F.tid >> 3; C.seg8 = F.tid & 7; C.it = F.wave >> 1; C.half = F.wave & 1;
    for (int item = blockIdx.x; item < 256; item += F.G) {
        const int xcd = item & 7, idx = item >> 3;
        C.chain = xcd * 8 + (idx >> 2); C.sl = idx & 3; C.b = C.chain >> 4; C.h = (C.chain >> 1) & 7; C.dir = C.chain & 1;
        f32x4 Sacc[2]; Sacc[0] = (f32x4){0.f, 0.f, 0.f, 0.f}; Sacc[1] = Sacc[0];
        __syncthreads();
        for (int i = F.tid; i < 32 * PK / 4; i += NT) ((LAS unsigned*)C.St)[i] = 0u;
        GdnRegs R0, R1;
        R0.gi = R0.bi = R1.gi = R1.bi = 0.f;
        gdn_load(C, R0, 0); gdn_load(C, R1, 1);
        for (int ci = 0; ci < 132; ci += 2) { gdn_chunk(C, R0, Sacc, ci); gdn_chunk(C, R1, Sacc, ci + 1); }
    }
}
typedef float f32x2v __attribute__((ext_vector_type(2)));
#define F2V(a, b) ((f32x2v){(a), (b)})
template <bool B> struct HgTag { static constexpr bool value = B; };
constexpr int HG_SPLIT = 76;
__device__ __forceinline__ void p5_hg_chunk(Frame& F, bf16* OB) {
    constexpr int PK = 272, PP = 144;
    LAS unsigned char* Qd = F.lds;
    LAS unsigned char* Kinv = Qd + 64 * PK;
    LAS unsigned char* Vv = Kinv + 64 * PK;
    LAS unsigned char* St = Vv + 64 * PP;
    LAS unsigned char* Pm = St + 64 * PK;
    LAS float* totd = (LAS float*)(Pm + 64 * PP);
    LAS float* tot8 = totd + 128;
    LAS float* tot8b = tot8 + 1024;
    LAS float* totdb = tot8b + 1024;
    const bf16* QFI = (const bf16*)(F.ws + WS_R1);
    bf16* JUNK = (bf16*)(F.ws + WS_AB);
    const int tid = F.tid, lane = F.lane, w = F.wave, fr = lane & 15, fq = lane >> 4;
    const int dp = lane, rg = w;
    const int vr = tid >> 3, vs = (tid & 7) * 8;
    const int it = w >> 1, half = w & 1;
    for (int item = blockIdx.x; item < 256; item += F.G) {
        const int part = item >> 7, base = item & 127;
        const int xcd = base & 7, idx = base >> 3, chain = xcd * 8 + (idx >> 1), sl = idx & 1;
        const int b = chain >> 4, h = (chain >> 1) & 7, dir = chain & 1;
        f32x4 Sacc[4];
#pragma unroll
        for (int ct = 0; ct < 4; ++ct) Sacc[ct] = (f32x4){0.f, 0.f, 0.f, 0.f};
        __syncthreads();
        for (int i = tid; i < 64 * PK / 4; i += NT) ((LAS unsigned*)St)[i] = 0u;
        unsigned qA[8], fA[8], qB[8], fB[8]; v4u vA, vB;
#define HG_LOAD(ci) do { \
            const int seg_ = (ci) < 4 ? 0 : 1, cs_ = seg_ == 0 ? (ci) : (ci) - 4, nch_ = seg_ == 0 ? 4 : 128, lo_ = (dir == 0 ? cs_ : nch_ - 1 - cs_) * 64 + seg_ * 256; \
            const bf16* cb_ = QFI + ((size_t)(b * 8 + h) * 8448 + lo_) * 512;     \
            _Pragma("unroll") for (int il = 0; il < 8; ++il) { const int i_ = rg * 8 + il; const bf16* rp_ = cb_ + (dir == 0 ? i_ : 63 - i_) * 512 + 2 * dp; \
                qraw[il] = *(const unsigned*)rp_; fraw[il] = *(const unsigned*)(rp_ + 128 + dir * 128); } \
            vraw = *(const v4u*)(cb_ + (dir == 0 ? vr : 63 - vr) * 512 + 384 + sl * 64 + vs); } while (0)
        auto chunk = [&](auto tag, const int ci, unsigned (&qraw)[8], unsigned (&fraw)[8], v4u& vraw) __attribute__((always_inline)) {
            constexpr bool FULL = decltype(tag)::value;
            const int seg = ci < 4 ? 0 : 1, cs = seg == 0 ? ci : ci - 4, nch = seg == 0 ? 4 : 128, lo = (dir == 0 ? cs : nch - 1 - cs) * 64;
            float f0[8], f1[8], p0[8], p1[8]; float r0 = 1.f, r1 = 1.f;
#pragma unroll
            for (int il = 0; il < 8; ++il) { f0[il] = __builtin_amdgcn_exp2f(bflo(fraw[il])); f1[il] = __builtin_amdgcn_exp2f(bfhi(fraw[il])); r0 *= f0[il]; r1 *= f1[il]; p0[il] = r0; p1[il] = r1; }
            *(LAS f32x2v*)(tot8 + rg * 128 + 2 * dp) = F2V(r0, r1);
            *(LAS v4u*)(Vv + vr * PP + vs * 2) = vraw;
            LDS_BARRIER();
            {
                float o0 = 1.f, o1 = 1.f, a0 = 1.f, a1 = 1.f;
#pragma unroll
                for (int g = 0; g < 8; ++g) { const f32x2v t = *(const LAS f32x2v*)(tot8 + g * 128 + 2 * dp); if (g < rg) { o0 *= t.x; o1 *= t.y; } a0 *= t.x; a1 *= t.y; }
                if (rg == 0) *(LAS f32x2v*)(totd + 2 * dp) = F2V(a0, a1);
                float n0 = __builtin_amdgcn_rcpf(p0[7] * o0), n1 = __builtin_amdgcn_rcpf(p1[7] * o1);
#pragma unroll
                for (int il = 7; il >= 0; --il) {
                    const float e0 = p0[il] * o0, e1 = p1[il] * o1;
                    const int o = (rg * 8 + il) * PK + dp * 4;
                    if constexpr (FULL) *(LAS unsigned*)(Qd + o) = pk2(bflo(qraw[il]) * e0, bfhi(qraw[il]) * e1);
                    *(LAS unsigned*)(Kinv + o) = pk2((1.f - f0[il]) * n0, (1.f - f1[il]) * n1);
                    n0 *= f0[il]; n1 *= f1[il];
                }
            }
            LDS_BARRIER();
            HG_LOAD(ci + 2 < 132 ? ci + 2 : 131);
            f32x4 acc_o[2];
            if constexpr (FULL) {
                bf16x8 aq[4], bs[2][4], bk[2][4];
#pragma unroll
                for (int ks = 0; ks < 4; ++ks) aq[ks] = ld_row(Qd, PK, it * 16, ks * 32, lane);
#pragma unroll
                for (int cc = 0; cc < 2; ++cc)
#pragma unroll
                    for (int ks = 0; ks < 4; ++ks) bs[cc][ks] = ld_row(St, PK, (2 * half + cc) * 16, ks * 32, lane);
                __builtin_amdgcn_sched_barrier(0);
#pragma unroll
                for (int jj = 0; jj < 2; ++jj)
#pragma unroll
                    for (int ks = 0; ks < 4; ++ks) bk[jj][ks] = ld_row(Kinv, PK, (2 * half + jj) * 16, ks * 32, lane);
#pragma unroll
                for (int cc = 0; cc < 2; ++cc) { acc_o[cc] = (f32x4){0.f, 0.f, 0.f, 0.f};
#pragma unroll
                    for (int ks = 0; ks < 4; ++ks) acc_o[cc] = MFMA16(aq[ks], bs[cc][ks], acc_o[cc]); }
                __builtin_amdgcn_sched_barrier(0);
#pragma unroll
                for (int jj = 0; jj < 2; ++jj) {
                    const int jt = 2 * half + jj;
                    f32x4 acc_s = (f32x4){0.f, 0.f, 0.f, 0.f};
                    if (jt <= it) {
#pragma unroll
                        for (int ks = 0; ks < 4; ++ks) acc_s = MFMA16(aq[ks], bk[jj][ks], acc_s);
                    }
#pragma unroll
                    for (int r = 0; r < 4; ++r) {
                        float v = acc_s[r];
                        if (jt == it && (4 * fq + r) < fr) v = 0.f;
                        *(LAS unsigned short*)(Pm + (it * 16 + 4 * fq + r) * PP + (jt * 16 + fr) * 2) = (unsigned short)f2bf(v);
                    }
                }
                LDS_BARRIER();
            }
            {
                const int nks = it >= 2 ? 2 : 1, d0 = 16 * w;
                bf16x8 ap[2], bv[2][2], ak[2], vv[4][2]; float td[4];
                if constexpr (FULL) {
                    ap[0] = ld_row(Pm, PP, it * 16, 0, lane); ap[1] = ld_row(Pm, PP, it * 16, 32, lane);
#pragma unroll
                    for (int cc = 0; cc < 2; ++cc)
#pragma unroll
                        for (int ks = 0; ks < 2; ++ks) bv[cc][ks] = ld_tr(Vv, PP, ks * 32, (2 * half + cc) * 16, lane);
                }
                ak[0] = ld_tr(Kinv, PK, 0, d0, lane); ak[1] = ld_tr(Kinv, PK, 32, d0, lane);
#pragma unroll
                for (int ct = 0; ct < 4; ++ct)
#pragma unroll
                    for (int ks = 0; ks < 2; ++ks) vv[ct][ks] = ld_tr(Vv, PP, ks * 32, ct * 16, lane);
#pragma unroll
                for (int r = 0; r < 4; ++r) td[r] = totd[d0 + 4 * fq + r];
                __builtin_amdgcn_sched_barrier(0);
                if constexpr (FULL) {
#pragma unroll
                for (int cc = 0; cc < 2; ++cc) {
#pragma unroll
                    for (int ks = 0; ks < 2; ++ks) if (ks < nks) acc_o[cc] = MFMA16(ap[ks], bv[cc][ks], acc_o[cc]);
                }
                {
#pragma unroll
                    for (int r = 0; r < 4; ++r) { const int i = it * 16 + 4 * fq + r, p = dir == 0 ? lo + i : lo + 63 - i;
                        bf16* op = seg == 1 ? OB + ((((size_t)dir * 4 + b) * 8 + h) * SEQ + p) * 128 + sl * 64 + 32 * half + fr
                                            : JUNK + ((blockIdx.x & 127) * NT + tid) * 32 + r;
                        op[0] = (bf16)f2bf(acc_o[0][r]); op[16] = (bf16)f2bf(acc_o[1][r]); }
                }
                }
#pragma unroll
                for (int ct = 0; ct < 4; ++ct) {
                    f32x4 acc = Sacc[ct];
#pragma unroll
                    for (int ks = 0; ks < 2; ++ks) acc = MFMA16(ak[ks], vv[ct][ks], acc);
#pragma unroll
                    for (int r = 0; r < 4; ++r) Sacc[ct][r] = acc[r] * td[r];
                    *(LAS v2u*)(St + (ct * 16 + fr) * PK + (d0 + 4 * fq) * 2) = (v2u){pk2(Sacc[ct][0], Sacc[ct][1]), pk2(Sacc[ct][2], Sacc[ct][3])};
                }
            }
            LDS_BARRIER();
        };
        auto state2 = [&](const int ci, unsigned (&q1)[8], unsigned (&f1r)[8], v4u& v1, unsigned (&q2)[8], unsigned (&f2r)[8], v4u& v2) __attribute__((always_inline)) {
            LAS unsigned char* KinvB = Qd; LAS unsigned char* VvB = Pm;
            float fa0[8], fa1[8], fb0[8], fb1[8], ea0, ea1, eb0, eb1;
            {
                float r0 = 1.f, r1 = 1.f;
#pragma unroll
                for (int il = 0; il < 8; ++il) { fa0[il] = __builtin_amdgcn_exp2f(bflo(f1r[il])); fa1[il] = __builtin_amdgcn_exp2f(bfhi(f1r[il])); r0 *= fa0[il]; r1 *= fa1[il]; }
                ea0 = r0; ea1 = r1;
                *(LAS f32x2v*)(tot8 + rg * 128 + 2 * dp) = F2V(r0, r1);
                *(LAS v4u*)(Vv + vr * PP + vs * 2) = v1;
                r0 = 1.f; r1 = 1.f;
#pragma unroll
                for (int il = 0; il < 8; ++il) { fb0[il] = __builtin_amdgcn_exp2f(bflo(f2r[il])); fb1[il] = __builtin_amdgcn_exp2f(bfhi(f2r[il])); r0 *= fb0[il]; r1 *= fb1[il]; }
                eb0 = r0; eb1 = r1;
                *(LAS f32x2v*)(tot8b + rg * 128 + 2 * dp) = F2V(r0, r1);
                *(LAS v4u*)(VvB + vr * PP + vs * 2) = v2;
            }
            LDS_BARRIER();
#define HG_KINV(T8, TD, KI, F0, F1, E0, E1) do { float o0 = 1.f, o1 = 1.f, a0 = 1.f, a1 = 1.f; \
                _Pragma("unroll") for (int g = 0; g < 8; ++g) { const f32x2v t = *(const LAS f32x2v*)(T8 + g * 128 + 2 * dp); if (g < rg) { o0 *= t.x; o1 *= t.y; } a0 *= t.x; a1 *= t.y; } \
                if (rg == 0) *(LAS f32x2v*)(TD + 2 * dp) = F2V(a0, a1); \
                float n0 = __builtin_amdgcn_rcpf(E0 * o0), n1 = __builtin_amdgcn_rcpf(E1 * o1); \
                _Pragma("unroll") for (int il = 7; il >= 0; --il) { *(LAS unsigned*)(KI + (rg * 8 + il) * PK + dp * 4) = pk2((1.f - F0[il]) * n0, (1.f - F1[il]) * n1); n0 *= F0[il]; n1 *= F1[il]; } } while (0)
            HG_KINV(tot8, totd, Kinv, fa0, fa1, ea0, ea1);
            HG_KINV(tot8b, totdb, KinvB, fb0, fb1, eb0, eb1);
#undef HG_KINV
            LDS_BARRIER();
            { const int c1 = ci + 4 < 132 ? ci + 4 : 131, c2 = ci + 5 < 132 ? ci + 5 : 131;
              { unsigned (&qraw)[8] = q1; unsigned (&fraw)[8] = f1r; v4u& vraw = v1; HG_LOAD(c1); }
              { unsigned (&qraw)[8] = q2; unsigned (&fraw)[8] = f2r; v4u& vraw = v2; HG_LOAD(c2); } }
            {
                const int d0 = 16 * w;
                bf16x8 ak[2], vv[4][2]; float td[4];
#pragma unroll
                for (int cc = 0; cc < 2; ++cc) {
                    LAS unsigned char* KI = cc == 0 ? Kinv : KinvB; LAS unsigned char* VI = cc == 0 ? Vv : VvB; LAS float* TD = cc == 0 ? totd : totdb;
                    ak[0] = ld_tr(KI, PK, 0, d0, lane); ak[1] = ld_tr(KI, PK, 32, d0, lane);
#pragma unroll
                    for (int ct = 0; ct < 4; ++ct)
#pragma unroll
                        for (int ks = 0; ks < 2; ++ks) vv[ct][ks] = ld_tr(VI, PP, ks * 32, ct * 16, lane);
#pragma unroll
                    for (int r = 0; r < 4; ++r) td[r] = TD[d0 + 4 * fq + r];
                    __builtin_amdgcn_sched_barrier(0);
#pragma unroll
                    for (int ct = 0; ct < 4; ++ct) {
                        f32x4 acc = Sacc[ct];
#pragma unroll
                        for (int ks = 0; ks < 2; ++ks) acc = MFMA16(ak[ks], vv[ct][ks], acc);
#pragma unroll
                        for (int r = 0; r < 4; ++r) Sacc[ct][r] = acc[r] * td[r];
                        if (cc == 1) *(LAS v2u*)(St + (ct * 16 + fr) * PK + (d0 + 4 * fq) * 2) = (v2u){pk2(Sacc[ct][0], Sacc[ct][1]), pk2(Sacc[ct][2], Sacc[ct][3])};
                    }
                    __builtin_amdgcn_sched_barrier(0);
                }
            }
            LDS_BARRIER();
        };
        { unsigned (&qraw)[8] = qA; unsigned (&fraw)[8] = fA; v4u& vraw = vA; HG_LOAD(0); }
        { unsigned (&qraw)[8] = qB; unsigned (&fraw)[8] = fB; v4u& vraw = vB; HG_LOAD(1); }
        if (part == 0) {
            for (int ci = 0; ci < HG_SPLIT; ci += 2) { chunk(HgTag<true>{}, ci, qA, fA, vA); chunk(HgTag<true>{}, ci + 1, qB, fB, vB); }
        } else {
            unsigned qC[8], fC[8], qD[8], fD[8]; v4u vC, vD;
            { unsigned (&qraw)[8] = qC; unsigned (&fraw)[8] = fC; v4u& vraw = vC; HG_LOAD(2); }
            { unsigned (&qraw)[8] = qD; unsigned (&fraw)[8] = fD; v4u& vraw = vD; HG_LOAD(3); }
            for (int ci = 0; ci < HG_SPLIT; ci += 4) { state2(ci, qA, fA, vA, qB, fB, vB); state2(ci + 2, qC, fC, vC, qD, fD, vD); }
            for (int ci = HG_SPLIT; ci < 132; ci += 2) { chunk(HgTag<true>{}, ci, qA, fA, vA); chunk(HgTag<true>{}, ci + 1, qB, fB, vB); }
        }
#undef HG_LOAD
    }
}
typedef unsigned v6u __attribute__((ext_vector_type(6)));
typedef unsigned v3u __attribute__((ext_vector_type(3)));
typedef v3u v3u_a4 __attribute__((aligned(4)));
typedef v4u v4u_a8 __attribute__((aligned(8)));
typedef float v32f __attribute__((ext_vector_type(32)));
typedef __bf16 v32bf __attribute__((ext_vector_type(32)));
__device__ __forceinline__ void side_work(Frame& F, int sid, int nside) {
    const float* w_in = late_arg(7); const float* w_pa = late_arg(14); const float* w_pb = late_arg(15); const float* w_o = late_arg(16); const float* w_query = late_arg(18);
    const float* sub_keys = late_arg(19); const float* expert_u = late_arg(20); const float* expert_v = late_arg(21);
    const int gw = sid * NWAVES + F.wave, NGW = nside * NWAVES;
    {
        LAS float* scr = (LAS float*)(F.lds + 49152 + F.wave * 8448);
        bf16* WTC = (bf16*)(F.ws + WS_WTC);
        constexpr int J3 = 16 * 32, J4 = 16 * 32, J5 = 16 * 64, J6 = 16 * 32, J7 = 16 * 32, J8 = 16 * 32, J9 = 16 * 64;
        for (int it = gw; it < J3 + J4 + J5 + J6 + J7 + J8 + J9; it += NGW) {
            int r = it;
        if (r < J3) { p0_transpose_item(w_in + C_GA, NIN, 1024, D, WTC, scr, r, F.lane); continue; } r -= J3;
        if (r < J4) { p0_transpose_item(w_in + C_GB, NIN, 1024, D, WTC + (size_t)1024 * D, scr, r, F.lane); continue; } r -= J4;
        if (r < J5) { p0_transpose_item(w_in + C_MG, NIN, 2048, D, WTC + (size_t)2048 * D, scr, r, F.lane); continue; } r -= J5;
        if (r < J6) { p0_transpose_item(w_pa, 1024, 1024, D, (bf16*)(F.ws + WS_WTPA), scr, r, F.lane, 2048); continue; } r -= J6;
        if (r < J7) { p0_transpose_item(w_pb, 1024, 1024, D, (bf16*)(F.ws + WS_WTPA) + 1024, scr, r, F.lane, 2048); continue; } r -= J7;
        if (r < J8) { p0_transpose_item(w_o, 1024, 1024, D, (bf16*)(F.ws + WS_WTO), scr, r, F.lane); continue; } r -= J8;
        p0_transpose_item(w_query, 2048, 2048, D, (bf16*)(F.ws + WS_WTQ), scr, r, F.lane);
        }
    }
    { const f32x4* sk = (const f32x4*)sub_keys; v2u* o = (v2u*)(F.ws + WS_SKB);
      for (int i = sid * NT + F.tid; i < 65536; i += nside * NT) { const f32x4 v = sk[i]; o[i] = (v2u){pk2(v.x, v.y), pk2(v.z, v.w)}; } }
    for (int row0 = 2 * gw; row0 < 2 * 16384; row0 += 2 * NGW) {
        f32x4 v[2][4]; float am[2];
#pragma unroll
        for (int k = 0; k < 2; ++k) { const int row = row0 + k, tb = row >> 14, r = row & 16383;
            const f32x4* sp = (const f32x4*)((tb == 0 ? expert_u : expert_v) + (size_t)r * D + 16 * F.lane);
#pragma unroll
            for (int q = 0; q < 4; ++q) v[k][q] = sp[q]; }
#pragma unroll
        for (int k = 0; k < 2; ++k) { float a = 0.f;
#pragma unroll
            for (int q = 0; q < 4; ++q) a = fmaxf(a, fmaxf(fmaxf(fabsf(v[k][q].x), fabsf(v[k][q].y)), fmaxf(fabsf(v[k][q].z), fabsf(v[k][q].w))));
            am[k] = a; }
#pragma unroll
        for (int o = 1; o < 64; o <<= 1) { am[0] = fmaxf(am[0], __shfl_xor(am[0], o)); am[1] = fmaxf(am[1], __shfl_xor(am[1], o)); }
#pragma unroll
        for (int k = 0; k < 2; ++k) { const int row = row0 + k, tb = row >> 14, r = row & 16383;
            const float scale = am[k] > 0.f ? am[k] * (1.f / 7.5f) : 1.f, inv = 1.f / scale;
            unsigned c[16];
#pragma unroll
            for (int q = 0; q < 4; ++q) {
#pragma unroll
                for (int i = 0; i < 4; ++i) {
                    const float x = v[k][q][i] * inv, a = fminf(fabsf(x), 7.5f);
                    int e = (int)(__builtin_bit_cast(unsigned, a) >> 23) - 127; e = e < 0 ? 0 : e;
                    const float m8 = __builtin_rintf(a * __builtin_bit_cast(float, (unsigned)(130 - e) << 23));
                    c[4 * q + i] = ((unsigned)(int)m8 + 8u * (unsigned)e) | (x < 0.f ? 32u : 0u); }
            }
            unsigned long long lo = 0ull;
#pragma unroll
            for (int i = 0; i < 10; ++i) lo |= (unsigned long long)c[i] << (6 * i);
            lo |= (unsigned long long)c[10] << 60;
            const unsigned d2 = (c[10] >> 4) | (c[11] << 2) | (c[12] << 8) | (c[13] << 14) | (c[14] << 20) | (c[15] << 26);
            *(v3u_a4*)(F.ws + (tb == 0 ? ws_eux(F.lane >> 3) + (size_t)r * 128 + 32 * ((F.lane & 7) >> 1) + 12 * (F.lane & 1)
                                      : WS_EV6 + (size_t)r * 768 + 12 * F.lane)) = (v3u){(unsigned)lo, (unsigned)(lo >> 32), d2};
            if (F.lane == 0) ((float*)(F.ws + WS_ESC))[row] = scale; }
    }
}

__device__ __forceinline__ void p10_h2(Frame& F) {
    const float* norm2_w = late_arg(17);
    const int gw = blockIdx.x * NWAVES + F.wave, NGW = F.G * NWAVES;
    const float* MOD = (const float*)(F.ws + WS_MOD); const bf16* X1 = (const bf16*)(F.ws + WS_R1); bf16* H2 = (bf16*)(F.ws + WS_H);
    {
        const float* sub_keys = late_arg(19); const bf16* WTQ = (const bf16*)(F.ws + WS_WTQ); bf16* WTF = (bf16*)(F.ws + WS_WTF);
        for (int row = gw; row < 2048; row += NGW) {
            const bf16* wq = WTQ + (size_t)(row >> 7) * 128 * D + 16 * F.lane; const float* sk = sub_keys + (size_t)row * 128;
            float a[16];
#pragma unroll
            for (int j = 0; j < 16; ++j) a[j] = 0.f;
#pragma unroll 4
            for (int d = 0; d < 128; ++d) { const float sv = sk[d]; const v4u w0 = *(const v4u*)(wq + (size_t)d * D), w1 = *(const v4u*)(wq + (size_t)d * D + 8);
#pragma unroll
                for (int e = 0; e < 4; ++e) { a[2 * e] = fmaf(sv, bflo(w0[e]), a[2 * e]); a[2 * e + 1] = fmaf(sv, bfhi(w0[e]), a[2 * e + 1]); a[8 + 2 * e] = fmaf(sv, bflo(w1[e]), a[8 + 2 * e]); a[9 + 2 * e] = fmaf(sv, bfhi(w1[e]), a[9 + 2 * e]); } }
            *(v4u*)(WTF + (size_t)row * D + 16 * F.lane) = (v4u){pk2(a[0], a[1]), pk2(a[2], a[3]), pk2(a[4], a[5]), pk2(a[6], a[7])};
            *(v4u*)(WTF + (size_t)row * D + 16 * F.lane + 8) = (v4u){pk2(a[8], a[9]), pk2(a[10], a[11]), pk2(a[12], a[13]), pk2(a[14], a[15])};
        }
    }
    for (int r0 = 2 * gw; r0 < NLAT; r0 += 2 * NGW) {
        v4u raw[2][2]; float ss[2];
#pragma unroll
        for (int k = 0; k < 2; ++k)
#pragma unroll
            for (int j = 0; j < 2; ++j) raw[k][j] = *(const v4u*)(X1 + (size_t)(r0 + k) * D + 512 * j + 8 * F.lane);
#pragma unroll
        for (int k = 0; k < 2; ++k) { float sq = 0.f;
#pragma unroll
            for (int j = 0; j < 2; ++j)
#pragma unroll
                for (int e = 0; e < 4; ++e) { const float a = bflo(raw[k][j][e]), b = bfhi(raw[k][j][e]); sq += a * a + b * b; }
            ss[k] = sq; }
#pragma unroll
        for (int o = 1; o < 64; o <<= 1) { ss[0] += __shfl_xor(ss[0], o); ss[1] += __shfl_xor(ss[1], o); }
        const float* md = MOD + (size_t)(r0 >> 13) * 6144;
#pragma unroll
        for (int j = 0; j < 2; ++j) { const int c0 = 512 * j + 8 * F.lane;
            const f32x4 w0 = *(const f32x4*)(norm2_w + c0), w1 = *(const f32x4*)(norm2_w + c0 + 4), h0 = *(const f32x4*)(md + 3072 + c0), h1 = *(const f32x4*)(md + 3072 + c0 + 4),
                        s0 = *(const f32x4*)(md + 4096 + c0), s1 = *(const f32x4*)(md + 4096 + c0 + 4);
#pragma unroll
            for (int k = 0; k < 2; ++k) { const float r = rsqrtf(ss[k] * (1.f / D) + EPS);
                const f32x4 x0 = (f32x4){bflo(raw[k][j].x), bfhi(raw[k][j].x), bflo(raw[k][j].y), bfhi(raw[k][j].y)}, x1 = (f32x4){bflo(raw[k][j].z), bfhi(raw[k][j].z), bflo(raw[k][j].w), bfhi(raw[k][j].w)};
                const f32x4 y0 = x0 * r * w0 * (s0 + 1.f) + h0, y1 = x1 * r * w1 * (s1 + 1.f) + h1;
                *(v4u*)(H2 + (size_t)(r0 + k) * D + c0) = (v4u){pk2(y0.x, y0.y), pk2(y0.z, y0.w), pk2(y1.x, y1.y), pk2(y1.z, y1.w)}; } }
    }
}

__device__ __forceinline__ void ins16(unsigned (&top)[16], unsigned x) {
#pragma unroll
    for (int k = 0; k < 16; ++k) { const unsigned hi = top[k] > x ? top[k] : x; x = top[k] > x ? x : top[k]; top[k] = hi; }
}
#define CAS_DESC(a, b) do { const unsigned hi_ = (a) > (b) ? (a) : (b), lo_ = (a) > (b) ? (b) : (a); (a) = hi_; (b) = lo_; } while (0)
__device__ __forceinline__ void bitonic_sort16_desc(unsigned (&v)[16]) {
#pragma unroll
    for (int k = 2; k <= 16; k <<= 1)
#pragma unroll
        for (int j = k >> 1; j > 0; j >>= 1)
#pragma unroll
            for (int i = 0; i < 16; ++i) { const int l = i ^ j; if (l > i) { if ((i & k) == 0) CAS_DESC(v[i], v[l]); else CAS_DESC(v[l], v[i]); } }
}
__device__ __forceinline__ void bitonic_merge16_desc(unsigned (&v)[16]) {
#pragma unroll
    for (int j = 8; j > 0; j >>= 1)
#pragma unroll
        for (int i = 0; i < 16; ++i) { const int l = i ^ j; if (l > i) CAS_DESC(v[i], v[l]); }
}
__device__ __forceinline__ float ord16_to_float(unsigned o) {
    const unsigned hb = (o & 0x8000u) ? (o ^ 0x8000u) : (~o & 0xffffu);
    return (float)__builtin_bit_cast(_Float16, (unsigned short)hb);
}
__device__ __forceinline__ void p12_topk(Frame& F) {
    const unsigned short* SCG = (const unsigned short*)(F.ws + WS_R1 + 128 * MiB);
    int* EIDX = (int*)(F.ws + WS_OB + 64 * MiB); float* EG = (float*)(F.ws + WS_OB + 80 * MiB);
    const int lane = F.lane, h = F.wave, tok = 16 * (lane & 3) + (lane >> 2);
    LAS unsigned char* PAY = (LAS unsigned char*)(F.lds + h * 16384);
    for (int item = blockIdx.x; item < NLAT / 64; item += F.G) {
        const int t0 = item * 64;
        unsigned top[2][16];
#pragma unroll
        for (int c = 0; c < 2; ++c) {
#pragma unroll
            for (int k = 0; k < 16; ++k) top[c][k] = 0u;
            const unsigned short* sp = SCG + ((size_t)(item * 8 + h) * 2 + c) * 8192 + lane;
            unsigned short raw[16], nxt[16];
#pragma unroll
            for (int k = 0; k < 16; ++k) raw[k] = sp[k * 64];
#pragma unroll 1
            for (int g = 0; g < 8; ++g) {
                const int gn = g < 7 ? g + 1 : 7;
#pragma unroll
                for (int k = 0; k < 16; ++k) nxt[k] = sp[(gn * 16 + k) * 64];
                unsigned grp[16];
#pragma unroll
                for (int k = 0; k < 16; ++k) { const int key = g * 16 + k; const unsigned hb = raw[k];
                    const unsigned o = (hb & 0x8000u) ? (~hb & 0xffffu) : (hb | 0x8000u); grp[k] = (o << 16) | (unsigned)(127 - key); }
                bitonic_sort16_desc(grp);
#pragma unroll
                for (int k = 0; k < 16; ++k) top[c][k] = top[c][k] > grp[15 - k] ? top[c][k] : grp[15 - k];
                bitonic_merge16_desc(top[c]);
#pragma unroll
                for (int k = 0; k < 16; ++k) raw[k] = nxt[k];
            }
        }
        float f1[16], f2[16];
#pragma unroll
        for (int k = 0; k < 16; ++k) { f1[k] = ord16_to_float(top[0][k] >> 16); f2[k] = ord16_to_float(top[1][k] >> 16);
            PAY[k * 64 + lane] = (unsigned char)(127u - (top[0][k] & 127u)); PAY[(16 + k) * 64 + lane] = (unsigned char)(127u - (top[1][k] & 127u)); }
        unsigned best[16];
#pragma unroll
        for (int k = 0; k < 16; ++k) best[k] = 0u;
#pragma unroll
        for (int i = 0; i < 16; ++i)
#pragma unroll
            for (int j = 0; j < 16; ++j)
                if ((i + 1) * (j + 1) <= 16) {
                    const unsigned bits = __builtin_bit_cast(unsigned, f1[i] + f2[j]);
                    const unsigned u = bits ^ ((bits & 0x80000000u) ? 0xffffffffu : 0x80000000u);
                    ins16(best, (u & 0xffffff00u) | (unsigned)(255 - (i * 16 + j)));
                }
        float val[16], esum = 0.f;
#pragma unroll
        for (int k = 0; k < 16; ++k) { const unsigned u = best[k] & 0xffffff00u; val[k] = __builtin_bit_cast(float, (u & 0x80000000u) ? (u ^ 0x80000000u) : ~u); }
        const float vmax = val[0];
#pragma unroll
        for (int k = 0; k < 16; ++k) { val[k] = __expf(val[k] - vmax); esum += val[k]; }
        const float rs = 1.f / esum;
        asm volatile("s_waitcnt lgkmcnt(0)" ::: "memory");
        int eidx[16];
#pragma unroll
        for (int k = 0; k < 16; ++k) { const unsigned flat = 255u - (best[k] & 255u); const unsigned i = flat >> 4, j = flat & 15u;
            eidx[k] = (int)PAY[i * 64 + lane] * 128 + (int)PAY[(16 + j) * 64 + lane]; }
        const size_t ob = ((size_t)(t0 + tok) * 8 + h) * 16;
        const float* ESC = (const float*)(F.ws + WS_ESC);
        float* EUS = (float*)(F.ws + WS_OB + 96 * MiB);
#pragma unroll
        for (int q = 0; q < 4; ++q) {
            *(v4u*)(EIDX + ob + 4 * q) = (v4u){(unsigned)eidx[4 * q], (unsigned)eidx[4 * q + 1], (unsigned)eidx[4 * q + 2], (unsigned)eidx[4 * q + 3]};
            *(f32x4*)(EG + ob + 4 * q) = (f32x4){val[4 * q] * rs * ESC[16384 + eidx[4 * q]], val[4 * q + 1] * rs * ESC[16384 + eidx[4 * q + 1]], val[4 * q + 2] * rs * ESC[16384 + eidx[4 * q + 2]], val[4 * q + 3] * rs * ESC[16384 + eidx[4 * q + 3]]};
            *(f32x4*)(EUS + ob + 4 * q) = (f32x4){ESC[eidx[4 * q]], ESC[eidx[4 * q + 1]], ESC[eidx[4 * q + 2]], ESC[eidx[4 * q + 3]]};
        }
    }
}

typedef __bf16 bf2_t __attribute__((ext_vector_type(2)));
__device__ __forceinline__ float dot2bf(unsigned a, unsigned b, float c) { return __builtin_amdgcn_fdot2_f32_bf16(__builtin_bit_cast(bf2_t, a), __builtin_bit_cast(bf2_t, b), c, false); }
template <int CTRL, int RMASK> __device__ __forceinline__ float dpp_get(float x) { return __builtin_bit_cast(float, __builtin_amdgcn_update_dpp(0, __builtin_bit_cast(int, x), CTRL, RMASK, 0xF, false)); }
__device__ __forceinline__ float wave_sum_uniform(float s) {
    s += dpp_get<0xB1, 0xF>(s); s += dpp_get<0x4E, 0xF>(s); s += dpp_get<0x124, 0xF>(s); s += dpp_get<0x128, 0xF>(s);
    s += dpp_get<0x142, 0xA>(s); s += dpp_get<0x143, 0xC>(s);
    return __builtin_bit_cast(float, __builtin_amdgcn_readlane(__builtin_bit_cast(int, s), 63));
}
__device__ __forceinline__ float gelu_erf(float v) {
    const float av = fabsf(v), t = __builtin_amdgcn_rcpf(fmaf(av, 0.2316418882f, 1.0f));
    float q = fmaf(t, 0.5307027145f, -0.7265760135f); q = fmaf(q, t, 0.7107068705f); q = fmaf(q, t, -0.142248368f); q = fmaf(q, t, 0.127414796f); q = q * t;
    const float e = __builtin_amdgcn_exp2f(v * v * -0.72134752044f);
    const float m = v * (q * e);
    return v < 0.f ? m : v - m;
}
__device__ __forceinline__ float half_sum_sel(float s, int hf) {
    s += dpp_get<0xB1, 0xF>(s); s += dpp_get<0x4E, 0xF>(s); s += dpp_get<0x124, 0xF>(s); s += dpp_get<0x128, 0xF>(s);
    s += dpp_get<0x142, 0xA>(s);
    const int lo = __builtin_amdgcn_readlane(__builtin_bit_cast(int, s), 31), hi = __builtin_amdgcn_readlane(__builtin_bit_cast(int, s), 63);
    return __builtin_bit_cast(float, hf ? hi : lo);
}
__device__ __forceinline__ v6u ld6(const unsigned char* p) { const v4u a = *(const v4u_a8*)p; const v2u b = *(const v2u*)(p + 16); return (v6u){a.x, a.y, a.z, a.w, b.x, b.y}; }
__device__ __forceinline__ void p13a_peer_u(Frame& F) {
    const int lane = F.lane, tg = lane >> 2, un = lane & 3;
    const bf16* H2 = (const bf16*)(F.ws + WS_H);
    const int* EIDX = (const int*)(F.ws + WS_OB + 64 * MiB);
    float* PD = (float*)(F.ws + WS_R1 + 128 * MiB);
    const int classes = F.G < 8 ? F.G : 8, cls = (int)blockIdx.x % classes, nwg = (F.G - cls + classes - 1) / classes;
    const int ws = ((int)blockIdx.x / classes) * NWAVES + F.wave, nws = nwg * NWAVES;
    for (int x = cls; x < 8; x += classes) {
        const unsigned char* UX = F.ws + ws_eux(x) + 32 * un;
        for (int grp = ws; grp < NLAT / 16; grp += nws) {
            const int t = grp * 16 + tg;
            unsigned hp[16];
#pragma unroll
            for (int q = 0; q < 4; ++q) { const v4u a = *(const v4u*)(H2 + (size_t)t * D + 128 * x + 32 * un + 8 * q); hp[4 * q] = a.x; hp[4 * q + 1] = a.y; hp[4 * q + 2] = a.z; hp[4 * q + 3] = a.w; }
            const v4u* ep = (const v4u*)(EIDX + (size_t)t * NPEER);
            float* pd = PD + ((size_t)x * NLAT + t) * NPEER;
            v6u U0[4], U1[4], U2[4], U3[4];
#define PU_LOAD(U, e_) do { _Pragma("unroll") for (int j_ = 0; j_ < 4; ++j_) U[j_] = ld6(UX + (size_t)(e_)[j_] * 128); } while (0)
#define PU_COMP(U, s4) do { f32x4 dq_; _Pragma("unroll") for (int j_ = 0; j_ < 4; ++j_) { const v32bf ub_ = __builtin_amdgcn_cvt_scalef32_pk32_bf16_fp6(U[j_], 1.0f); float d_ = 0.f; \
                _Pragma("unroll") for (int i_ = 0; i_ < 16; ++i_) { const bf2_t a_ = {ub_[2 * i_], ub_[2 * i_ + 1]}; d_ = __builtin_amdgcn_fdot2_f32_bf16(a_, __builtin_bit_cast(bf2_t, hp[i_]), d_, false); } \
                d_ += dpp_get<0xB1, 0xF>(d_); d_ += dpp_get<0x4E, 0xF>(d_); dq_[j_] = d_; } \
            if (un == 0) *(f32x4*)(pd + 4 * (s4)) = dq_; } while (0)
            v4u e3 = ep[3];
            { const v4u e0 = ep[0], e1 = ep[1], e2 = ep[2]; PU_LOAD(U0, e0); PU_LOAD(U1, e1); PU_LOAD(U2, e2); }
            for (int s4 = 0; s4 < 32; s4 += 4) {
                const int nb = s4 + 4 < 32 ? s4 + 4 : 28;
                const v4u n0 = ep[nb], n1 = ep[nb + 1], n2 = ep[nb + 2], n3 = ep[nb + 3];
                PU_LOAD(U3, e3); PU_COMP(U0, s4);
                PU_LOAD(U0, n0); PU_COMP(U1, s4 + 1);
                PU_LOAD(U1, n1); PU_COMP(U2, s4 + 2);
                PU_LOAD(U2, n2); PU_COMP(U3, s4 + 3);
                e3 = n3;
            }
#undef PU_LOAD
#undef PU_COMP
        }
    }
}
__device__ __forceinline__ void p13_peer(Frame& F) {
    const float* final_norm_w = late_arg(22);
    const int gw = blockIdx.x * NWAVES + F.wave, NGW = F.G * NWAVES, lane = F.lane, hf = lane >> 5, li = lane & 31;
    const float* MOD = (const float*)(F.ws + WS_MOD); const bf16* X1 = (const bf16*)(F.ws + WS_R1);
    const unsigned char* EV6 = F.ws + WS_EV6;
    const int* EIDX = (const int*)(F.ws + WS_OB + 64 * MiB); const float* EG = (const float*)(F.ws + WS_OB + 80 * MiB); const float* EUS = (const float*)(F.ws + WS_OB + 96 * MiB);
    const float* PD = (const float*)(F.ws + WS_R1 + 128 * MiB);
    int eN0 = 0, eN1 = 0; float pN0[8], pN1[8], uN0 = 0.f, uN1 = 0.f, gN0 = 0.f, gN1 = 0.f;
#define PEER_TOK(tt) do { eN0 = EIDX[(size_t)(tt) * NPEER + lane]; eN1 = EIDX[(size_t)(tt) * NPEER + 64 + lane]; \
        uN0 = EUS[(size_t)(tt) * NPEER + lane]; uN1 = EUS[(size_t)(tt) * NPEER + 64 + lane]; gN0 = EG[(size_t)(tt) * NPEER + lane]; gN1 = EG[(size_t)(tt) * NPEER + 64 + lane]; \
        _Pragma("unroll") for (int x_ = 0; x_ < 8; ++x_) { pN0[x_] = PD[((size_t)x_ * NLAT + (tt)) * NPEER + lane]; pN1[x_] = PD[((size_t)x_ * NLAT + (tt)) * NPEER + 64 + lane]; } } while (0)
    if (gw < NLAT) PEER_TOK(gw);
    for (int t = gw; t < NLAT; t += NGW) {
        float y[32];
#pragma unroll
        for (int i = 0; i < 32; ++i) y[i] = 0.f;
        const int ei0 = eN0, ei1 = eN1;
        float d0 = 0.f, d1 = 0.f;
#pragma unroll
        for (int x_ = 0; x_ < 8; ++x_) { d0 += pN0[x_]; d1 += pN1[x_]; }
        const int ac0 = __builtin_bit_cast(int, gelu_erf(d0 * uN0) * gN0), ac1 = __builtin_bit_cast(int, gelu_erf(d1 * uN1) * gN1);
        { const int tn = t + NGW < NLAT ? t + NGW : t; PEER_TOK(tn); }
        constexpr int NPB = 4;
        v6u V0[NPB], V1[NPB]; int A0[NPB], A1[NPB];
#define PEER_LOAD(V, A, bt) do { const bool lo_ = (bt) < 32 / NPB; const int se_ = lo_ ? ei0 : ei1, sa_ = lo_ ? ac0 : ac1; \
            _Pragma("unroll") for (int p_ = 0; p_ < NPB; ++p_) { const int sl_ = ((((bt) * 2 * NPB + 2 * p_) & 63) + hf) << 2; \
                const unsigned off_ = (unsigned)__builtin_amdgcn_ds_bpermute(sl_, se_) * 768u + 24u * (unsigned)li; \
                V[p_] = ld6(EV6 + off_); A[p_] = __builtin_amdgcn_ds_bpermute(sl_, sa_); } } while (0)
#define PEER_COMP(V, A) do { \
            _Pragma("unroll") for (int p_ = 0; p_ < NPB; ++p_) { const float act_ = __builtin_bit_cast(float, A[p_]); \
                const v32f vv_ = __builtin_amdgcn_cvt_scalef32_pk32_f32_fp6(V[p_], 1.0f); \
                _Pragma("unroll") for (int j_ = 0; j_ < 32; ++j_) y[j_] = fmaf(act_, vv_[j_], y[j_]); } } while (0)
        PEER_LOAD(V0, A0, 0);
        for (int bt = 0; bt < 64 / NPB; bt += 2) {
            PEER_LOAD(V1, A1, bt + 1);
            PEER_COMP(V0, A0);
            PEER_LOAD(V0, A0, bt + 2 < 64 / NPB ? bt + 2 : 64 / NPB - 1);
            PEER_COMP(V1, A1);
        }
#undef PEER_LOAD
#undef PEER_COMP
        float yy[16];
#pragma unroll
        for (int i = 0; i < 16; ++i) { const float a = y[i] + __shfl_xor(y[i], 32), b = y[16 + i] + __shfl_xor(y[16 + i], 32); yy[i] = hf ? b : a; }
        const float* g2 = MOD + (size_t)(t >> 13) * 6144 + 5120;
        const int ch0 = 32 * li + 16 * hf;
        float x2[16]; float ss = 0.f;
        const v4u xa = *(const v4u*)(X1 + (size_t)t * D + ch0), xb = *(const v4u*)(X1 + (size_t)t * D + ch0 + 8);
#pragma unroll
        for (int q = 0; q < 4; ++q) { const int col = ch0 + 4 * q;
            const unsigned w0 = q < 2 ? xa[2 * q] : xb[2 * q - 4], w1 = q < 2 ? xa[2 * q + 1] : xb[2 * q - 3];
            const f32x4 xv = (f32x4){bflo(w0), bfhi(w0), bflo(w1), bfhi(w1)}, gv = *(const f32x4*)(g2 + col);
#pragma unroll
            for (int i = 0; i < 4; ++i) { const float v = xv[i] + gv[i] * yy[q * 4 + i]; x2[q * 4 + i] = v; ss += v * v; } }
        const float r = rsqrtf(wave_sum(ss) * (1.f / D) + EPS);
#pragma unroll
        for (int q = 0; q < 4; ++q) { const int col = ch0 + 4 * q; const f32x4 wv = *(const f32x4*)(final_norm_w + col); f32x4 o;
#pragma unroll
            for (int i = 0; i < 4; ++i) o[i] = x2[q * 4 + i] * r * wv[i];
            *(f32x4*)(F.out + (size_t)t * D + col) = o; }
    }
}
#undef PEER_TOK
struct Args { const float* in[23]; float* out; unsigned char* ws; };
__global__ void __launch_bounds__(NT, 2) fwd_megakernel(Args args) {
    extern __shared__ __attribute__((aligned(16))) unsigned char lds[];
    Frame F;
    F.lds = (LAS unsigned char*)lds;
    F.tid = threadIdx.x; F.lane = F.tid & 63; F.wave = __builtin_amdgcn_readfirstlane(F.tid >> 6); F.G = gridDim.x;
    F.x = args.in[0]; F.c = args.in[1]; F.ctx = args.in[2]; F.c_ctx = args.in[3]; F.w_ada = args.in[4]; F.b_ada = args.in[5]; F.norm1_w = args.in[6]; F.w_in = args.in[7];
    F.lb_logits = args.in[12]; F.w_pa = args.in[14];
    F.w_pb = args.in[15]; F.w_o = args.in[16]; F.w_query = args.in[18]; F.sub_keys = args.in[19];
    F.out = args.out; F.ws = args.ws;
    volatile LAS unsigned* MISC = (volatile LAS unsigned*)(F.lds + MISC_OFF);
    if (F.tid < 64) MISC[F.tid] = 0u;
    __syncthreads();
    XcdBarrier bar = xcd_barrier_post((unsigned*)(F.ws + WS_CTL) + CW_BAR, MISC + 8);
#define GRID_BAR() xcd_barrier(bar)
    unsigned char* ws = F.ws;
    bf16* OA = (bf16*)F.out;
    bf16* OB = (bf16*)(ws + WS_OB);

#ifndef PROBE_MASK
#define PROBE_MASK 0
#endif
#define PHASE_IDS() do { asm volatile("" : "+v"(F.tid)); F.lane = F.tid & 63; { GAS unsigned char* wg_ = (GAS unsigned char*)F.ws; GAS float* og_ = (GAS float*)F.out; asm volatile("" : "+s"(wg_), "+s"(og_)); F.ws = (unsigned char*)wg_; F.out = (float*)og_; } ws = F.ws; OA = (bf16*)F.out; OB = (bf16*)(ws + WS_OB); } while (0)
#define PH(k, ...) do { PHASE_IDS(); __VA_ARGS__; if ((PROBE_MASK >> (k)) & 1) { GRID_BAR(); __VA_ARGS__; } } while (0)
    PH(0, p0_prologue(F));
    GRID_BAR();
    PH(1, p1_h(F));
    GRID_BAR();
    PH(2, {
        pg8::Gemm g{(const pg8::bf16_t*)(ws + WS_H), (const pg8::bf16_t*)(ws + WS_WTA), NROW, NA, D}; pg8::StaticOrder S; S.init(NROW, NA, F.G, (int)blockIdx.x);
        pg8::EpiA E{(pg8::bf16_t*)(ws + WS_R1), (float*)(ws + WS_AB), late_arg(9), late_arg(10)};
        pg8::gemm_phase<pg8::EpiA, pg8::StaticOrder, true, true>(F.lds, g, S, E);
    });
    GRID_BAR();
    PH(3, p2b_gdn_prep(F));
    GRID_BAR();
    PH(15, p3a_gdn_tw(F));
    GRID_BAR();
    PH(4, p3_gdn_chunk(F, OA));
    GRID_BAR();
    PH(5, {
        pg8::Gemm g{(const pg8::bf16_t*)(ws + WS_H), (const pg8::bf16_t*)(ws + WS_WTB), NROW, 4096, D}; pg8::StaticOrder S; S.init(NROW, 4096, F.G, (int)blockIdx.x);
        pg8::EpiB E{(pg8::bf16_t*)(ws + WS_R1), (const float*)(ws + WS_LB)};
        pg8::gemm_phase<pg8::EpiB, pg8::StaticOrder, true, true>(F.lds, g, S, E);
    });
    GRID_BAR();
    PH(6, { p5_hg_chunk(F, OB); if (F.G < 256) side_work(F, (int)blockIdx.x, F.G); else if ((int)blockIdx.x < 128) side_work(F, (int)blockIdx.x, 128); });
    GRID_BAR();
    PHASE_IDS();
    {
        pg8::Gemm g{(const pg8::bf16_t*)(ws + WS_H) + (size_t)NCTX * D, (const pg8::bf16_t*)(ws + WS_WTC), NLAT, 4096, D}; pg8::StaticOrder S; S.init(NLAT, 4096, F.G, (int)blockIdx.x);
        pg8::EpiC E{(pg8::bf16_t*)(ws + WS_R1), (const pg8::bf16_t*)OA, (pg8::bf16_t*)(ws + WS_R1 + 128 * MiB), (pg8::bf16_t*)OB, late_arg(11), late_arg(13), (LAS float*)(F.lds + RING_BYTES)};
        pg8::gemm_phase<pg8::EpiC, pg8::StaticOrder, true, true>(F.lds, g, S, E);
    }
    GRID_BAR();
    PH(8, {
        pg8::Gemm g{(const pg8::bf16_t*)(ws + WS_R1 + 128 * MiB), (const pg8::bf16_t*)(ws + WS_WTPA), NLAT, 1024, 2048}; pg8::StaticOrder S; S.init(NLAT, 1024, F.G, (int)blockIdx.x);
        pg8::EpiMerge E{(pg8::bf16_t*)(OA + (size_t)NLAT * 1024), (const pg8::bf16_t*)(ws + WS_R1)};
        pg8::gemm_phase<pg8::EpiMerge, pg8::StaticOrder, true, true>(F.lds, g, S, E);
    });
    GRID_BAR();
    PH(10, {
        pg8::Gemm g{(const pg8::bf16_t*)(OA + (size_t)NLAT * 1024), (const pg8::bf16_t*)(ws + WS_WTO), NLAT, 1024, D}; pg8::StaticOrder S; S.init(NLAT, 1024, F.G, (int)blockIdx.x);
        pg8::EpiResid E{(pg8::bf16_t*)(ws + WS_R1), late_arg(0), (const float*)(ws + WS_MOD)};
        pg8::gemm_phase<pg8::EpiResid, pg8::StaticOrder, true, true>(F.lds, g, S, E);
    });
    GRID_BAR();
    PH(11, p10_h2(F));
    GRID_BAR();
    PH(12, {
        pg8::Gemm g{(const pg8::bf16_t*)(ws + WS_H), (const pg8::bf16_t*)(ws + WS_WTF), NLAT, 2048, D}; pg8::StaticOrder S; S.init(NLAT, 2048, F.G, (int)blockIdx.x);
        pg8::EpiScoreT E{(unsigned short*)(ws + WS_R1 + 128 * MiB)};
        pg8::gemm_phase<pg8::EpiScoreT, pg8::StaticOrder, true, true>(F.lds, g, S, E);
    });
    GRID_BAR();
    PH(13, p12_topk(F));
    GRID_BAR();
    PH(14, p13a_peer_u(F));
    GRID_BAR();
    PH(16, p13_peer(F));
}

extern "C" void kernel_launch(void* const* d_in, const int* in_sizes, int n_in, void* d_out, int out_size, void* d_ws, size_t ws_size, hipStream_t stream) {
    static int grid = 0;
    if (grid == 0) {
        if (n_in != 23 || ws_size < WS_END) { fprintf(stderr, "kernel_launch: unexpected n_in %d or ws_size %zu (< %zu)\n", n_in, ws_size, (size_t)WS_END); grid = -1; return; }
        int dev = 0, cus = 0, per_cu = 0;
        if (hipGetDevice(&dev) != hipSuccess || hipDeviceGetAttribute(&cus, hipDeviceAttributeMultiprocessorCount, dev) != hipSuccess) { grid = -1; return; }
        if (hipFuncSetAttribute((const void*)fwd_megakernel, hipFuncAttributeMaxDynamicSharedMemorySize, LDS_BYTES) != hipSuccess) { fprintf(stderr, "kernel_launch: hipFuncSetAttribute failed\n"); grid = -1; return; }
        if (hipOccupancyMaxActiveBlocksPerMultiprocessor(&per_cu, (const void*)fwd_megakernel, NT, LDS_BYTES) != hipSuccess || per_cu < 1) { fprintf(stderr, "kernel_launch: occupancy query says %d\n", per_cu); per_cu = 1; }
        (void)hipGetLastError();
        grid = cus;
    }
    if (grid < 0) return;
    (void)hipMemsetAsync((char*)d_ws + WS_CTL, 0, CTL_ZERO_BYTES, stream);
    Args a{};
    for (int i = 0; i < 23; ++i) a.in[i] = (const float*)d_in[i];
    a.out = (float*)d_out; a.ws = (unsigned char*)d_ws;
    hipLaunchKernelGGL(fwd_megakernel, dim3(grid), dim3(NT), LDS_BYTES, stream, a);
}
```

Measured before the change: 2.984 ms.

## Precompute merge gate factors, store PEER partial dots in bf16, switch GDN to buffer ops

Several independent changes land together. The merge-gate sigmoid ratio and the output sigmoid gate are now computed once in the projection epilogue and stored as separate planes, so the merge GEMM only multiplies. PEER partial dot products are stored as bf16 instead of fp32, and the expert-scale gathers are moved from the routing stage into the combine stage, which drops the EUS buffer. Expert-index and gate writes are staged through LDS to coalesce them. GDN loads and stores now use buffer intrinsics with precomputed offsets, the adaLN GEMV is split over more blocks, and weight transposes are moved behind the norm stage with reversed item order. The bf16 partial sums lose some precision.

```diff
diff --git a/kernel.hip b/kernel.hip
--- a/kernel.hip
+++ b/kernel.hip
@@ -373,15 +373,19 @@
         asm volatile("" : "+v"(fr), "+v"(fq));
         const int row0 = u.pm * BM + wr * 64 + fr;
         if (u.pn >= 8) {
-            const int col0 = (u.pn - 8) * BM + wc * 32 + 8 * fq;
+            const int ch0 = (u.pn - 8) * HALF + wc * 32 + 8 * fq;
 #pragma unroll
             for (int ai = 0; ai < 2; ++ai)
 #pragma unroll
-                for (int m = 0; m < 4; ++m) { bf16_t* rowp = G + (size_t)(row0 + ai * HALF + m * 16) * 2048 + col0;
-#pragma unroll
-                    for (int bj = 0; bj < 2; ++bj) { const f32x4 v0 = acc[ai][bj][m][0], v1 = acc[ai][bj][m][1];
-                        u32x4 w; w.x = cvt_pk_bf16(v0[0], v0[1]); w.y = cvt_pk_bf16(v0[2], v0[3]); w.z = cvt_pk_bf16(v1[0], v1[1]); w.w = cvt_pk_bf16(v1[2], v1[3]);
-                        *(u32x4*)(rowp + bj * HALF) = w; } }
+                for (int m = 0; m < 4; ++m) { const size_t ro = (size_t)(row0 + ai * HALF + m * 16) * 1024 + ch0;
+                    float rr[8], gb[8];
+#pragma unroll
+                    for (int e = 0; e < 8; ++e) { const float a = acc[ai][0][m][e >> 2][e & 3], b = acc[ai][1][m][e >> 2][e & 3];
+                        const float ea = __builtin_amdgcn_exp2f(a * -1.44269504089f), eb = __builtin_amdgcn_exp2f(fminf(b * -1.44269504089f, 60.f));
+                        const float ib = __builtin_amdgcn_rcpf(1.f + eb);
+                        rr[e] = (1.f + eb) * __builtin_amdgcn_rcpf(1.f + ea); gb[e] = ib; }
+                    *(u32x4*)(G + ro) = (u32x4){cvt_pk_bf16(rr[0], rr[1]), cvt_pk_bf16(rr[2], rr[3]), cvt_pk_bf16(rr[4], rr[5]), cvt_pk_bf16(rr[6], rr[7])};
+                    *(u32x4*)(G + (size_t)32768 * 1024 + ro) = (u32x4){cvt_pk_bf16(gb[0], gb[1]), cvt_pk_bf16(gb[2], gb[3]), cvt_pk_bf16(gb[4], gb[5]), cvt_pk_bf16(gb[6], gb[7])}; }
             return;
         }
         const bool isB = (u.pn >> 2) != 0; const float* nw = isB ? wb : wa;
@@ -539,20 +543,18 @@
         const int row0 = u.pm * BM + wr * 64 + fr, col0 = u.pn * BM + wc * 32 + 8 * fq;
 #pragma unroll
         for (int ai = 0; ai < 2; ++ai) {
-            u32x4 ga[4][2], gb[4][2];
+            u32x4 ga[4][2];
 #pragma unroll
             for (int m = 0; m < 4; ++m)
 #pragma unroll
-                for (int bj = 0; bj < 2; ++bj) { const bf16_t* gp = G + (size_t)(row0 + ai * HALF + m * 16) * 2048 + col0 + bj * HALF; ga[m][bj] = *(const u32x4*)gp; gb[m][bj] = *(const u32x4*)(gp + 1024); }
+                for (int bj = 0; bj < 2; ++bj) ga[m][bj] = *(const u32x4*)(G + (size_t)(row0 + ai * HALF + m * 16) * 1024 + col0 + bj * HALF);
 #pragma unroll
             for (int m = 0; m < 4; ++m)
 #pragma unroll
                 for (int bj = 0; bj < 2; ++bj)
 #pragma unroll
                     for (int e = 0; e < 4; ++e) {
-                        const float ea0 = __builtin_amdgcn_exp2f(bflo(ga[m][bj][e]) * -1.44269504089f), ea1 = __builtin_amdgcn_exp2f(bfhi(ga[m][bj][e]) * -1.44269504089f);
-                        const float eb0 = __builtin_amdgcn_exp2f(fminf(bflo(gb[m][bj][e]) * -1.44269504089f, 60.f)), eb1 = __builtin_amdgcn_exp2f(fminf(bfhi(gb[m][bj][e]) * -1.44269504089f, 60.f));
-                        const float r0 = (1.f + eb0) * __builtin_amdgcn_rcpf(1.f + ea0), r1 = (1.f + eb1) * __builtin_amdgcn_rcpf(1.f + ea1);
+                        const float r0 = bflo(ga[m][bj][e]), r1 = bfhi(ga[m][bj][e]);
                         if (e < 2) { acc[ai][bj][m][0][2 * e] *= r0; acc[ai][bj][m][0][2 * e + 1] *= r1; } else { acc[ai][bj][m][1][2 * e - 4] *= r0; acc[ai][bj][m][1][2 * e - 3] *= r1; }
                     }
             asm volatile("" ::: "memory");
@@ -567,13 +569,13 @@
 #pragma unroll
             for (int m = 0; m < 4; ++m)
 #pragma unroll
-                for (int bj = 0; bj < 2; ++bj) g[m][bj] = *(const u32x4*)(G + (size_t)(row0 + ai * HALF + m * 16) * 2048 + 1024 + col0 + bj * HALF);
+                for (int bj = 0; bj < 2; ++bj) g[m][bj] = *(const u32x4*)(G + (size_t)32768 * 1024 + (size_t)(row0 + ai * HALF + m * 16) * 1024 + col0 + bj * HALF);
 #pragma unroll
             for (int m = 0; m < 4; ++m)
 #pragma unroll
                 for (int bj = 0; bj < 2; ++bj) { const u32x4 gg = g[m][bj]; const f32x4 v0 = acc[ai][bj][m][0], v1 = acc[ai][bj][m][1];
-                    u32x4 w; w.x = cvt_pk_bf16(sigmoidf_(bflo(gg.x)) * v0[0], sigmoidf_(bfhi(gg.x)) * v0[1]); w.y = cvt_pk_bf16(sigmoidf_(bflo(gg.y)) * v0[2], sigmoidf_(bfhi(gg.y)) * v0[3]);
-                    w.z = cvt_pk_bf16(sigmoidf_(bflo(gg.z)) * v1[0], sigmoidf_(bfhi(gg.z)) * v1[1]); w.w = cvt_pk_bf16(sigmoidf_(bflo(gg.w)) * v1[2], sigmoidf_(bfhi(gg.w)) * v1[3]);
+                    u32x4 w; w.x = cvt_pk_bf16(bflo(gg.x) * v0[0], bfhi(gg.x) * v0[1]); w.y = cvt_pk_bf16(bflo(gg.y) * v0[2], bfhi(gg.y) * v0[3]);
+                    w.z = cvt_pk_bf16(bflo(gg.z) * v1[0], bfhi(gg.z) * v1[1]); w.w = cvt_pk_bf16(bflo(gg.w) * v1[2], bfhi(gg.w) * v1[3]);
                     *(u32x4*)(O + (size_t)(row0 + ai * HALF + m * 16) * 1024 + col0 + bj * HALF) = w; }
             asm volatile("" ::: "memory");
         }
@@ -598,34 +600,38 @@
     {
         LAS float* sc = (LAS float*)F.lds;
         LAS float* red = (LAS float*)(F.lds + 32768);
-        if ((int)blockIdx.x < 96) {
+        if ((int)blockIdx.x < 192) {
             for (int i = F.tid; i < 5120; i += NT) { const int r = i >> 10, k = i & 1023; const float v = r < 4 ? F.c[r * 1024 + k] : F.c_ctx[k]; sc[i] = siluf_(v); }
             __syncthreads();
             float* MOD = (float*)(F.ws + WS_MOD);
-            for (int grp = blockIdx.x; grp < 96; grp += F.G) {
-                const int col = grp * 64 + F.lane, ks = F.wave;
+            for (int grp = blockIdx.x; grp < 192; grp += F.G) {
+                const int cl = F.lane & 31, kh = F.lane >> 5, col = grp * 32 + cl, k0 = F.wave * 128 + kh * 64;
                 float acc[5] = {0.f, 0.f, 0.f, 0.f, 0.f};
-                for (int k = ks * 128; k < ks * 128 + 128; ++k) { const float w = F.w_ada[(size_t)k * 6144 + col];
+#pragma unroll 16
+                for (int k = k0; k < k0 + 64; ++k) { const float w = F.w_ada[(size_t)k * 6144 + col];
 #pragma unroll
                     for (int r = 0; r < 5; ++r) acc[r] = fmaf(sc[r * 1024 + k], w, acc[r]); }
 #pragma unroll
-                for (int r = 0; r < 5; ++r) red[(ks * 5 + r) * 64 + F.lane] = acc[r];
+                for (int r = 0; r < 5; ++r) red[((F.wave * 2 + kh) * 5 + r) * 32 + cl] = acc[r];
                 __syncthreads();
-                if (F.tid < 320) { const int r = F.tid >> 6; float s = 0.f;
-#pragma unroll
-                    for (int q = 0; q < 8; ++q) s += red[(q * 5 + r) * 64 + F.lane];
-                    MOD[r * 6144 + col] = s + F.b_ada[col]; }
+                if (F.tid < 160) { const int r = F.tid >> 5, c2 = F.tid & 31; float s2 = 0.f;
+#pragma unroll
+                    for (int q = 0; q < 16; ++q) s2 += red[(q * 5 + r) * 32 + c2];
+                    MOD[r * 6144 + grp * 32 + c2] = s2 + F.b_ada[grp * 32 + c2]; }
                 __syncthreads();
             }
         }
-        if (blockIdx.x == 96) { float* LB = (float*)(F.ws + WS_LB); for (int i = F.tid; i < 1024; i += NT) LB[i] = sigmoidf_(F.lb_logits[i] - F.lb_logits[1024 + i]); }
-    }
+        if ((int)blockIdx.x == 200 % F.G) { float* LB = (float*)(F.ws + WS_LB); for (int i = F.tid; i < 1024; i += NT) LB[i] = sigmoidf_(F.lb_logits[i] - F.lb_logits[1024 + i]); }
+    }
+}
+
+__device__ __forceinline__ void p0_weights(Frame& F) {
     LAS float* scr = (LAS float*)(F.lds + 49152 + F.wave * 8448);
     const int gw = blockIdx.x * NWAVES + F.wave, NGW = F.G * NWAVES;
     bf16* WTA = (bf16*)(F.ws + WS_WTA); bf16* WTB = (bf16*)(F.ws + WS_WTB); bf16* WTC = (bf16*)(F.ws + WS_WTC);
     constexpr int I0 = 16 * 96, I1 = 16 * 1, I2 = 16 * 128, I3 = 16 * 32, I4 = 16 * 32, I5 = 16 * 64, I6 = 16 * 32, I7 = 16 * 32, I8 = 16 * 32, I9 = 16 * 64;
     constexpr int NITEMS = I0 + I1 + I2 + I3 + I4 + I5 + I6 + I7 + I8 + I9;
-    for (int it = gw; it < I0 + I1 + I2; it += NGW) {
+    for (int it = NGW - 1 - gw; it < I0 + I1 + I2; it += NGW) {
         int r = it;
         if (r < I0) { p0_transpose_item(F.w_in + C_QKV, NIN, 3072, D, WTA, scr, r, F.lane); continue; } r -= I0;
         if (r < I1) { p0_transpose_item(F.w_in + C_AB, NIN, 32, D, WTA + (size_t)3072 * D, scr, r, F.lane); continue; } r -= I1;
@@ -653,6 +659,7 @@
         if (r < NCTX) { src = F.ctx + (size_t)r * D; md = MOD + 4 * 6144; } else { src = F.x + (size_t)(r - NCTX) * D; md = MOD + (size_t)((r - NCTX) >> 13) * 6144; }
         norm_mod_row_bf16(src, F.norm1_w, md, md + 1024, H + (size_t)r * D, F.lane);
     }
+    p0_weights(F);
 }
 
 typedef short s16x4 __attribute__((ext_vector_type(4)));
@@ -864,15 +871,19 @@
 }
 
 struct GdnCtx { LAS unsigned char *Kb, *Qb, *Wn, *VB, *Tm, *QKd, *St, *Vt, *Vst; LAS float *gcs, *bet; const bf16* QKVC; const float* GCB; const unsigned char* TW; bf16* OA; bf16* JUNK;
-                int lane, w, fr, fq, li, seg8, it, half, b, h, dir, sl, chain; };
+                int lane, w, fr, fq, li, seg8, it, half, b, h, dir, sl, chain;
+                __amdgpu_buffer_rsrc_t rQ, rT, rG, rO, rJ; unsigned vq, vv, vt, vw, vgb, vgg, vo, vj; };
 struct GdnRegs { v4u q0, q1, k0, k1, t0, w0, w1; v2u vv; float gi, bi; };
 __device__ __forceinline__ void gdn_load(const GdnCtx& C, GdnRegs& R, int ci) {
-    const bf16* rp = C.QKVC + ((size_t)(C.b * 8 + C.h) * 8448 + gdn_pos(C.dir, ci, C.li)) * 384 + C.seg8 * 16;
-    R.q0 = *(const v4u*)rp; R.q1 = *(const v4u*)(rp + 8); R.k0 = *(const v4u*)(rp + 128); R.k1 = *(const v4u*)(rp + 136);
-    R.vv = *(const v2u*)(rp + 256 - C.seg8 * 16 + C.sl * 32 + C.seg8 * 4);
-    const unsigned char* src = C.TW + (size_t)(C.chain * 132 + ci) * 24576;
-    R.t0 = *(const v4u*)(src + C.li * 128 + C.seg8 * 16); R.w0 = *(const v4u*)(src + 8192 + C.li * 256 + C.seg8 * 32); R.w1 = *(const v4u*)(src + 8192 + C.li * 256 + C.seg8 * 32 + 16);
-    { const float* gp = C.GCB + (size_t)(C.chain * 132 + ci) * 128; R.bi = gp[64 + C.li]; R.gi = gp[(C.w & 1) * 64 + C.lane]; }
+    const int seg = ci < 4 ? 0 : 1, cs = seg == 0 ? ci : ci - 4, nch = seg == 0 ? 4 : 128, lo = (C.dir == 0 ? cs : nch - 1 - cs) * 64;
+    const unsigned sq = (unsigned)(((C.b * 8 + C.h) * 8448 + seg * 256 + lo) * 768);
+    R.q0 = __builtin_amdgcn_raw_buffer_load_b128(C.rQ, C.vq, sq, 0); R.q1 = __builtin_amdgcn_raw_buffer_load_b128(C.rQ, C.vq + 16, sq, 0);
+    R.k0 = __builtin_amdgcn_raw_buffer_load_b128(C.rQ, C.vq + 256, sq, 0); R.k1 = __builtin_amdgcn_raw_buffer_load_b128(C.rQ, C.vq + 272, sq, 0);
+    R.vv = __builtin_amdgcn_raw_buffer_load_b64(C.rQ, C.vv, sq, 0);
+    const unsigned st = (unsigned)((C.chain * 132 + ci) * 24576);
+    R.t0 = __builtin_amdgcn_raw_buffer_load_b128(C.rT, C.vt, st, 0); R.w0 = __builtin_amdgcn_raw_buffer_load_b128(C.rT, C.vw, st, 0); R.w1 = __builtin_amdgcn_raw_buffer_load_b128(C.rT, C.vw + 16, st, 0);
+    const unsigned sg = (unsigned)((C.chain * 132 + ci) * 512);
+    R.bi = __builtin_bit_cast(float, __builtin_amdgcn_raw_buffer_load_b32(C.rG, C.vgb, sg, 0)); R.gi = __builtin_bit_cast(float, __builtin_amdgcn_raw_buffer_load_b32(C.rG, C.vgg, sg, 0));
 }
 __device__ __forceinline__ void gdn_chunk(const GdnCtx& C, GdnRegs& R, f32x4 (&Sacc)[2], int ci) {
     constexpr int PK = 272, PP = 144, PV = 80;
@@ -952,11 +963,12 @@
 #pragma unroll
         for (int ks = 0; ks < 2; ++ks) if (2 * ks <= it) acc_o = MFMA16(qd[ks], vt[ks], acc_o);
         {
-#pragma unroll
-            for (int r = 0; r < 4; ++r) { const int i = it * 16 + 4 * fq + r, t = C.dir == 0 ? lo + i : lo + 63 - i;
-                bf16* op = seg == 1 ? C.OA + ((((size_t)C.dir * 8 + C.h) * 4 + C.sl) * NLAT + (size_t)C.b * SEQ + t) * 32 + half * 16 + fr
-                                    : C.JUNK + r;
-                *op = (bf16)f2bf(acc_o[r]); }
+            const unsigned so = (unsigned)((((C.dir * 8 + C.h) * 4 + C.sl) * NLAT + C.b * SEQ + lo) * 64);
+#pragma unroll
+            for (int r = 0; r < 4; ++r) {
+                const unsigned short ov = (unsigned short)f2bf(acc_o[r]);
+                if (seg == 1) __builtin_amdgcn_raw_buffer_store_b16(ov, C.rO, C.dir == 0 ? C.vo + 64 * r : C.vo - 64 * r, so, 0);
+                else __builtin_amdgcn_raw_buffer_store_b16(ov, C.rJ, C.vj + 2 * r, 0, 0); }
         }
 #pragma unroll
         for (int ct = 0; ct < 2; ++ct) {
@@ -974,11 +986,18 @@
     GdnCtx C;
     C.Kb = F.lds; C.Qb = C.Kb + 64 * PK; C.Wn = C.Qb + 64 * PK; C.VB = C.Wn + 64 * PK; C.Tm = C.VB + 64 * PV; C.QKd = C.Tm + 64 * PP; C.St = C.QKd + 64 * PP;
     C.Vt = C.St + 32 * PK; C.Vst = C.Vt + 32 * PP; C.gcs = (LAS float*)(C.Vst + 32 * PP); C.bet = C.gcs + 64;
-    C.QKVC = (const bf16*)(F.ws + WS_QKVC); C.GCB = (const float*)(F.ws + WS_GCB); C.TW = F.ws + WS_R1; C.OA = OA; C.JUNK = (bf16*)(F.ws + WS_AB) + (blockIdx.x * NT + F.tid) * 8;
+    C.QKVC = (const bf16*)(F.ws + WS_QKVC); C.GCB = (const float*)(F.ws + WS_GCB); C.TW = F.ws + WS_R1; C.OA = OA; C.JUNK = (bf16*)(F.ws + WS_AB) + (blockIdx.x * NT) * 8;
     C.lane = F.lane; C.w = F.wave; C.fr = F.lane & 15; C.fq = F.lane >> 4; C.li = F.tid >> 3; C.seg8 = F.tid & 7; C.it = F.wave >> 1; C.half = F.wave & 1;
+    C.rQ = __builtin_amdgcn_make_buffer_rsrc((void*)C.QKVC, 0, 0x7fffffff, 0x00020000); C.rT = __builtin_amdgcn_make_buffer_rsrc((void*)C.TW, 0, 0x7fffffff, 0x00020000);
+    C.rG = __builtin_amdgcn_make_buffer_rsrc((void*)C.GCB, 0, 0x7fffffff, 0x00020000); C.rO = __builtin_amdgcn_make_buffer_rsrc((void*)C.OA, 0, 0x7fffffff, 0x00020000);
+    C.rJ = __builtin_amdgcn_make_buffer_rsrc((void*)C.JUNK, 0, 0x7fffffff, 0x00020000);
+    C.vt = (unsigned)(C.li * 128 + C.seg8 * 16); C.vw = (unsigned)(8192 + C.li * 256 + C.seg8 * 32); C.vgb = (unsigned)((64 + C.li) * 4); C.vgg = (unsigned)(((C.w & 1) * 64 + C.lane) * 4);
+    C.vj = (unsigned)(F.tid * 16);
     for (int item = blockIdx.x; item < 256; item += F.G) {
         const int xcd = item & 7, idx = item >> 3;
         C.chain = xcd * 8 + (idx >> 2); C.sl = idx & 3; C.b = C.chain >> 4; C.h = (C.chain >> 1) & 7; C.dir = C.chain & 1;
+        { const int rl = C.dir == 0 ? C.li : 63 - C.li; C.vq = (unsigned)(rl * 768 + C.seg8 * 32); C.vv = (unsigned)(rl * 768 + 512 + C.sl * 64 + C.seg8 * 8);
+          const int i0 = C.it * 16 + 4 * C.fq; C.vo = (unsigned)(((C.dir == 0 ? i0 : 63 - i0) * 32 + C.half * 16 + C.fr) * 2); }
         f32x4 Sacc[2]; Sacc[0] = (f32x4){0.f, 0.f, 0.f, 0.f}; Sacc[1] = Sacc[0];
         __syncthreads();
         for (int i = F.tid; i < 32 * PK / 4; i += NT) ((LAS unsigned*)C.St)[i] = 0u;
@@ -1221,7 +1240,9 @@
             int r = it;
         if (r < J3) { p0_transpose_item(w_in + C_GA, NIN, 1024, D, WTC, scr, r, F.lane); continue; } r -= J3;
         if (r < J4) { p0_transpose_item(w_in + C_GB, NIN, 1024, D, WTC + (size_t)1024 * D, scr, r, F.lane); continue; } r -= J4;
-        if (r < J5) { p0_transpose_item(w_in + C_MG, NIN, 2048, D, WTC + (size_t)2048 * D, scr, r, F.lane); continue; } r -= J5;
+        if (r < J5) {
+            const int c0 = 32 * (r % 64), nr0 = ((c0 & 1023) >> 7) * 256 + (c0 >> 10) * 128 + (c0 & 127);
+            p0_transpose_item(w_in + C_MG, NIN, 2048, D, WTC + ((size_t)2048 + nr0) * D - (size_t)c0 * D, scr, r, F.lane); continue; } r -= J5;
         if (r < J6) { p0_transpose_item(w_pa, 1024, 1024, D, (bf16*)(F.ws + WS_WTPA), scr, r, F.lane, 2048); continue; } r -= J6;
         if (r < J7) { p0_transpose_item(w_pb, 1024, 1024, D, (bf16*)(F.ws + WS_WTPA) + 1024, scr, r, F.lane, 2048); continue; } r -= J7;
         if (r < J8) { p0_transpose_item(w_o, 1024, 1024, D, (bf16*)(F.ws + WS_WTO), scr, r, F.lane); continue; } r -= J8;
@@ -1399,14 +1420,20 @@
 #pragma unroll
         for (int k = 0; k < 16; ++k) { const unsigned flat = 255u - (best[k] & 255u); const unsigned i = flat >> 4, j = flat & 15u;
             eidx[k] = (int)PAY[i * 64 + lane] * 128 + (int)PAY[(16 + j) * 64 + lane]; }
-        const size_t ob = ((size_t)(t0 + tok) * 8 + h) * 16;
-        const float* ESC = (const float*)(F.ws + WS_ESC);
-        float* EUS = (float*)(F.ws + WS_OB + 96 * MiB);
-#pragma unroll
-        for (int q = 0; q < 4; ++q) {
-            *(v4u*)(EIDX + ob + 4 * q) = (v4u){(unsigned)eidx[4 * q], (unsigned)eidx[4 * q + 1], (unsigned)eidx[4 * q + 2], (unsigned)eidx[4 * q + 3]};
-            *(f32x4*)(EG + ob + 4 * q) = (f32x4){val[4 * q] * rs * ESC[16384 + eidx[4 * q]], val[4 * q + 1] * rs * ESC[16384 + eidx[4 * q + 1]], val[4 * q + 2] * rs * ESC[16384 + eidx[4 * q + 2]], val[4 * q + 3] * rs * ESC[16384 + eidx[4 * q + 3]]};
-            *(f32x4*)(EUS + ob + 4 * q) = (f32x4){ESC[eidx[4 * q]], ESC[eidx[4 * q + 1]], ESC[eidx[4 * q + 2]], ESC[eidx[4 * q + 3]]};
+        {
+            LAS unsigned char* TE = PAY + 4096; LAS unsigned char* TG = TE + 64 * 80;
+#pragma unroll
+            for (int q = 0; q < 4; ++q) {
+                *(LAS v4u*)(TE + lane * 80 + q * 16) = (v4u){(unsigned)eidx[4 * q], (unsigned)eidx[4 * q + 1], (unsigned)eidx[4 * q + 2], (unsigned)eidx[4 * q + 3]};
+                *(LAS f32x4*)(TG + lane * 80 + q * 16) = (f32x4){val[4 * q] * rs, val[4 * q + 1] * rs, val[4 * q + 2] * rs, val[4 * q + 3] * rs}; }
+            asm volatile("s_waitcnt lgkmcnt(0)" ::: "memory");
+#pragma unroll
+            for (int k = 0; k < 4; ++k) {
+                const int pl = (lane >> 2) + 16 * k, q = lane & 3, tk = 16 * (pl & 3) + (pl >> 2);
+                const size_t ob = ((size_t)(t0 + tk) * 8 + h) * 16 + 4 * q;
+                *(v4u*)(EIDX + ob) = *(const LAS v4u*)(TE + pl * 80 + q * 16);
+                *(f32x4*)(EG + ob) = *(const LAS f32x4*)(TG + pl * 80 + q * 16);
+            }
         }
     }
 }
@@ -1437,7 +1464,7 @@
     const int lane = F.lane, tg = lane >> 2, un = lane & 3;
     const bf16* H2 = (const bf16*)(F.ws + WS_H);
     const int* EIDX = (const int*)(F.ws + WS_OB + 64 * MiB);
-    float* PD = (float*)(F.ws + WS_R1 + 128 * MiB);
+    unsigned short* PD = (unsigned short*)(F.ws + WS_R1 + 128 * MiB);
     const int classes = F.G < 8 ? F.G : 8, cls = (int)blockIdx.x % classes, nwg = (F.G - cls + classes - 1) / classes;
     const int ws = ((int)blockIdx.x / classes) * NWAVES + F.wave, nws = nwg * NWAVES;
     for (int x = cls; x < 8; x += classes) {
@@ -1447,14 +1474,20 @@
             unsigned hp[16];
 #pragma unroll
             for (int q = 0; q < 4; ++q) { const v4u a = *(const v4u*)(H2 + (size_t)t * D + 128 * x + 32 * un + 8 * q); hp[4 * q] = a.x; hp[4 * q + 1] = a.y; hp[4 * q + 2] = a.z; hp[4 * q + 3] = a.w; }
-            const v4u* ep = (const v4u*)(EIDX + (size_t)t * NPEER);
-            float* pd = PD + ((size_t)x * NLAT + t) * NPEER;
+            LAS unsigned* IDL = (LAS unsigned*)(F.lds + F.wave * 8448);
+            { const v4u* src = (const v4u*)(EIDX + (size_t)grp * 16 * NPEER) + lane; v4u tmp[8];
+#pragma unroll
+                for (int j = 0; j < 8; ++j) tmp[j] = src[64 * j];
+#pragma unroll
+                for (int j = 0; j < 8; ++j) { const int f = 64 * j + lane; *(LAS v4u*)(IDL + (f >> 5) * 132 + 4 * (f & 31)) = tmp[j]; } }
+            const LAS v4u* ep = (const LAS v4u*)(IDL + tg * 132);
+            unsigned short* pd = PD + ((size_t)x * NLAT + t) * NPEER;
             v6u U0[4], U1[4], U2[4], U3[4];
 #define PU_LOAD(U, e_) do { _Pragma("unroll") for (int j_ = 0; j_ < 4; ++j_) U[j_] = ld6(UX + (size_t)(e_)[j_] * 128); } while (0)
 #define PU_COMP(U, s4) do { f32x4 dq_; _Pragma("unroll") for (int j_ = 0; j_ < 4; ++j_) { const v32bf ub_ = __builtin_amdgcn_cvt_scalef32_pk32_bf16_fp6(U[j_], 1.0f); float d_ = 0.f; \
                 _Pragma("unroll") for (int i_ = 0; i_ < 16; ++i_) { const bf2_t a_ = {ub_[2 * i_], ub_[2 * i_ + 1]}; d_ = __builtin_amdgcn_fdot2_f32_bf16(a_, __builtin_bit_cast(bf2_t, hp[i_]), d_, false); } \
                 d_ += dpp_get<0xB1, 0xF>(d_); d_ += dpp_get<0x4E, 0xF>(d_); dq_[j_] = d_; } \
-            if (un == 0) *(f32x4*)(pd + 4 * (s4)) = dq_; } while (0)
+            if (un == 0) *(v2u*)(pd + 4 * (s4)) = (v2u){pk2(dq_[0], dq_[1]), pk2(dq_[2], dq_[3])}; } while (0)
             v4u e3 = ep[3];
             { const v4u e0 = ep[0], e1 = ep[1], e2 = ep[2]; PU_LOAD(U0, e0); PU_LOAD(U1, e1); PU_LOAD(U2, e2); }
             for (int s4 = 0; s4 < 32; s4 += 4) {
@@ -1476,13 +1509,14 @@
     const int gw = blockIdx.x * NWAVES + F.wave, NGW = F.G * NWAVES, lane = F.lane, hf = lane >> 5, li = lane & 31;
     const float* MOD = (const float*)(F.ws + WS_MOD); const bf16* X1 = (const bf16*)(F.ws + WS_R1);
     const unsigned char* EV6 = F.ws + WS_EV6;
-    const int* EIDX = (const int*)(F.ws + WS_OB + 64 * MiB); const float* EG = (const float*)(F.ws + WS_OB + 80 * MiB); const float* EUS = (const float*)(F.ws + WS_OB + 96 * MiB);
-    const float* PD = (const float*)(F.ws + WS_R1 + 128 * MiB);
-    int eN0 = 0, eN1 = 0; float pN0[8], pN1[8], uN0 = 0.f, uN1 = 0.f, gN0 = 0.f, gN1 = 0.f;
+    const int* EIDX = (const int*)(F.ws + WS_OB + 64 * MiB); const float* EG = (const float*)(F.ws + WS_OB + 80 * MiB); const float* ESC = (const float*)(F.ws + WS_ESC);
+    const unsigned short* PD = (const unsigned short*)(F.ws + WS_R1 + 128 * MiB);
+    int eN0 = 0, eN1 = 0; unsigned pN0[8], pN1[8]; float uN0 = 0.f, uN1 = 0.f, gN0 = 0.f, gN1 = 0.f, vN0 = 0.f, vN1 = 0.f;
 #define PEER_TOK(tt) do { eN0 = EIDX[(size_t)(tt) * NPEER + lane]; eN1 = EIDX[(size_t)(tt) * NPEER + 64 + lane]; \
-        uN0 = EUS[(size_t)(tt) * NPEER + lane]; uN1 = EUS[(size_t)(tt) * NPEER + 64 + lane]; gN0 = EG[(size_t)(tt) * NPEER + lane]; gN1 = EG[(size_t)(tt) * NPEER + 64 + lane]; \
+        gN0 = EG[(size_t)(tt) * NPEER + lane]; gN1 = EG[(size_t)(tt) * NPEER + 64 + lane]; \
         _Pragma("unroll") for (int x_ = 0; x_ < 8; ++x_) { pN0[x_] = PD[((size_t)x_ * NLAT + (tt)) * NPEER + lane]; pN1[x_] = PD[((size_t)x_ * NLAT + (tt)) * NPEER + 64 + lane]; } } while (0)
-    if (gw < NLAT) PEER_TOK(gw);
+#define PEER_SC() do { uN0 = ESC[eN0]; uN1 = ESC[eN1]; vN0 = ESC[16384 + eN0]; vN1 = ESC[16384 + eN1]; } while (0)
+    if (gw < NLAT) { PEER_TOK(gw); PEER_SC(); }
     for (int t = gw; t < NLAT; t += NGW) {
         float y[32];
 #pragma unroll
@@ -1490,8 +1524,8 @@
         const int ei0 = eN0, ei1 = eN1;
         float d0 = 0.f, d1 = 0.f;
 #pragma unroll
-        for (int x_ = 0; x_ < 8; ++x_) { d0 += pN0[x_]; d1 += pN1[x_]; }
-        const int ac0 = __builtin_bit_cast(int, gelu_erf(d0 * uN0) * gN0), ac1 = __builtin_bit_cast(int, gelu_erf(d1 * uN1) * gN1);
+        for (int x_ = 0; x_ < 8; ++x_) { d0 += __builtin_bit_cast(float, pN0[x_] << 16); d1 += __builtin_bit_cast(float, pN1[x_] << 16); }
+        const int ac0 = __builtin_bit_cast(int, gelu_erf(d0 * uN0) * (gN0 * vN0)), ac1 = __builtin_bit_cast(int, gelu_erf(d1 * uN1) * (gN1 * vN1));
         { const int tn = t + NGW < NLAT ? t + NGW : t; PEER_TOK(tn); }
         constexpr int NPB = 4;
         v6u V0[NPB], V1[NPB]; int A0[NPB], A1[NPB];
@@ -1504,7 +1538,14 @@
                 const v32f vv_ = __builtin_amdgcn_cvt_scalef32_pk32_f32_fp6(V[p_], 1.0f); \
                 _Pragma("unroll") for (int j_ = 0; j_ < 32; ++j_) y[j_] = fmaf(act_, vv_[j_], y[j_]); } } while (0)
         PEER_LOAD(V0, A0, 0);
-        for (int bt = 0; bt < 64 / NPB; bt += 2) {
+        for (int bt = 0; bt < 32 / NPB; bt += 2) {
+            PEER_LOAD(V1, A1, bt + 1);
+            PEER_COMP(V0, A0);
+            PEER_LOAD(V0, A0, bt + 2);
+            PEER_COMP(V1, A1);
+        }
+        PEER_SC();
+        for (int bt = 32 / NPB; bt < 64 / NPB; bt += 2) {
             PEER_LOAD(V1, A1, bt + 1);
             PEER_COMP(V0, A0);
             PEER_LOAD(V0, A0, bt + 2 < 64 / NPB ? bt + 2 : 64 / NPB - 1);
@@ -1534,6 +1575,7 @@
     }
 }
 #undef PEER_TOK
+#undef PEER_SC
 struct Args { const float* in[23]; float* out; unsigned char* ws; };
 __global__ void __launch_bounds__(NT, 2) fwd_megakernel(Args args) {
     extern __shared__ __attribute__((aligned(16))) unsigned char lds[];
```

Result: no change. 2.930 ms (-1.8%).
